# Kernel tuning notes

Hardware: AMD Instinct MI355X
Metric: run time of the kernel (lower is better)

Reference implementation:

```python
"""One inference step of a hybrid autoregressive decoder trunk (DEPTH layers) serving a prompt group and a sample group with the same weights.

Per layer:
  a = RMSNorm(x)*(1+scale1)+shift1                       (adaLN from per-sequence c)
  one combined input projection -> [HGRN2 q,f,i,g | GatedDeltaNet q,k,v,z,beta,a | branch gates a,b]
  HGRN2 branch: gated linear recurrence with state expansion, lower-bounded forget gate, output gate
  GatedDeltaNet branch: causal depthwise conv (width 4) + SiLU on q/k/v, L2-norm q/k, per-head decay, delta rule, gated RMSNorm
  merge = sigmoid(gate_a)*(o_hgrn W_a) + sigmoid(gate_b)*(o_gdn W_b); mix = merge W_o
  x = x + gate1 * RMSNorm(mix)                               (sandwich norm)
  a = RMSNorm(x)*(1+scale2)+shift2; x = x + gate2 * RMSNorm(relu(a W_up)^2 W_down)

Inputs:
  x_prompt (BATCH, SEQ, D_MODEL)            new sequences, positions 0..SEQ-1
  x_sample (DEC_BATCH, DEC_SEQ, D_MODEL)    new tokens at positions PAST_LEN..PAST_LEN+DEC_SEQ-1
  state_hgrn (DEPTH, DEC_BATCH, HG_HEADS, HG_DK, HG_DV)        HGRN2 recurrent state
  state_gdn  (DEPTH, DEC_BATCH, GDN_V_HEADS, GDN_DK, GDN_DV)   gated-delta recurrent state
  cache_conv (DEPTH, DEC_BATCH, CONV_W-1, CONV_CH)             last CONV_W-1 pre-conv q/k/v rows
  c_prompt (BATCH, D_MODEL), c_sample (DEC_BATCH, D_MODEL)     conditioning vectors
  weights with a leading DEPTH axis (lb_logits has DEPTH+1 rows)
Returns the tuple:
  y_prompt (BATCH, SEQ, D_MODEL), y_sample (DEC_BATCH, DEC_SEQ, D_MODEL),
  state_hgrn_prompt (DEPTH, BATCH, HG_HEADS, HG_DK, HG_DV),
  state_gdn_prompt (DEPTH, BATCH, GDN_V_HEADS, GDN_DK, GDN_DV),
  cache_conv_prompt (DEPTH, BATCH, CONV_W-1, CONV_CH),
  state_hgrn_sample (DEPTH, DEC_BATCH, HG_HEADS, HG_DK, HG_DV),
  state_gdn_sample (DEPTH, DEC_BATCH, GDN_V_HEADS, GDN_DK, GDN_DV),
  cache_conv_sample (DEPTH, DEC_BATCH, CONV_W-1, CONV_CH)
"""
import math
import jax
import jax.numpy as jnp
from jax import lax
import numpy as np

D_MODEL = 2048
BATCH = 4
SEQ = 2048
DEPTH = 1
DEC_BATCH = 128
DEC_SEQ = 4

HG_HEADS = 16
HG_DK = 128
HG_DV = 128
HG_CHUNK = 32
GDN_QK_HEADS = 16
GDN_V_HEADS = 32
GDN_DK = 128
GDN_DV = 128
GDN_CHUNK = 64
CONV_W = 4
D_FF = 4 * D_MODEL
NORM_EPS = 1e-6

HG_W = HG_HEADS * HG_DK
HG_VW = HG_HEADS * HG_DV
GDN_QK_W = GDN_QK_HEADS * GDN_DK
GDN_V_W = GDN_V_HEADS * GDN_DV
CONV_CH = 2 * GDN_QK_W + GDN_V_W
GDN_SCALE = GDN_DK ** -0.5
IN_SPLITS = (HG_W, HG_W, HG_VW, HG_VW, GDN_QK_W, GDN_QK_W, GDN_V_W, GDN_V_W, GDN_V_HEADS, GDN_V_HEADS, D_MODEL, D_MODEL)
N_IN = 4 * HG_W + 2 * GDN_QK_W + 2 * GDN_V_W + 2 * GDN_V_HEADS + 2 * D_MODEL


def rmsnorm(x, g):
    x32 = x.astype(jnp.float32)
    return x32 * lax.rsqrt(jnp.mean(x32 * x32, axis=-1, keepdims=True) + NORM_EPS) * g.astype(jnp.float32)


def l2norm(x):
    return x * lax.rsqrt(jnp.sum(x * x, axis=-1, keepdims=True) + NORM_EPS)


def to_chunks(x, C, n):
    B, T = x.shape[0], x.shape[1]
    x = jnp.pad(x, [(0, 0), (0, n * C - T)] + [(0, 0)] * (x.ndim - 2))
    x = x.reshape((B, n, C) + x.shape[2:])
    return jnp.moveaxis(x, (1, 3), (0, 2))


def from_chunks(x, T):
    n, B, H, C, D = x.shape
    x = jnp.moveaxis(x, (0, 2), (1, 3)).reshape(B, n * C, H, D)
    return x[:, :T]


def hgrn2_scan(q, f, inp, S0):
    """HGRN2: S_t = diag(f_t) S_{t-1} + (1-f_t) outer i_t ; o_t = S_t^T q_t (chunkwise, exact per token).
    q, f: (B,T,H,DK); inp: (B,T,H,DV); S0: (B,H,DK,DV)."""
    T = q.shape[1]
    C = min(HG_CHUNK, T)
    n = -(-T // C)
    log_f = jnp.log(f)
    k = 1.0 - f
    qc, gc, kc, ic = [to_chunks(a, C, n) for a in (q, log_f, k, inp)]
    causal = jnp.tril(jnp.ones((C, C), dtype=bool))
    ref = C // 2

    def step(S, xs):
        q_, g_, k_, i_ = xs
        G = jnp.cumsum(g_, axis=2)
        G_ref = G[:, :, ref:ref + 1]
        G_last = G[:, :, C - 1:C]
        A = jnp.einsum('bhtd,bhsd->bhts', q_ * jnp.exp(G - G_ref), k_ * jnp.exp(G_ref - G))
        A = jnp.where(causal, A, 0.0)
        o = (jnp.einsum('bhts,bhsv->bhtv', A, i_)
             + jnp.einsum('bhtd,bhdv->bhtv', q_ * jnp.exp(G), S))
        S = (jnp.exp(G_last[:, :, 0])[..., None] * S
             + jnp.einsum('bhsd,bhsv->bhdv', k_ * jnp.exp(G_last - G), i_))
        return S, o

    S, o = lax.scan(step, S0, (qc, gc, kc, ic))
    return from_chunks(o, T), S


def gdn_scan(q, k, v, log_a, beta, S0):
    """Gated delta rule: S_t = a_t (I - b_t k_t k_t^T) S_{t-1} + b_t k_t v_t^T ; o_t = S_t^T q_t
    (chunkwise WY form, exact per token). q,k: (B,T,H,DK); v: (B,T,H,DV); log_a, beta: (B,T,H)."""
    T = q.shape[1]
    C = min(GDN_CHUNK, T)
    n = -(-T // C)
    qc, kc, vc, gc, bc = [to_chunks(a, C, n) for a in (q, k, v, log_a, beta)]
    incl = jnp.tril(jnp.ones((C, C), dtype=bool))
    strict = jnp.tril(jnp.ones((C, C), dtype=bool), -1)
    eye = jnp.eye(C, dtype=jnp.float32)

    def step(S, xs):
        q_, k_, v_, g_, b_ = xs
        gam = jnp.cumsum(g_, axis=-1)
        L = jnp.exp(jnp.where(incl, gam[..., :, None] - gam[..., None, :], -jnp.inf))
        kb = k_ * b_[..., None]
        A = jnp.where(strict, jnp.einsum('bhtd,bhsd->bhts', kb, k_) * L, 0.0)
        rhs = jnp.concatenate([v_ * b_[..., None], kb * jnp.exp(gam)[..., None]], axis=-1)
        X = lax.linalg.triangular_solve(A + eye, rhs, left_side=True, lower=True, unit_diagonal=True)
        u, w = X[..., :GDN_DV], X[..., GDN_DV:]
        v_new = u - jnp.einsum('bhtd,bhdv->bhtv', w, S)
        attn = jnp.einsum('bhtd,bhsd->bhts', q_, k_) * L
        o = (jnp.einsum('bhtd,bhdv->bhtv', q_ * jnp.exp(gam)[..., None], S)
             + jnp.einsum('bhts,bhsv->bhtv', attn, v_new))
        g_last = gam[..., C - 1:C]
        S = (jnp.exp(g_last)[..., None] * S
             + jnp.einsum('bhsd,bhsv->bhdv', k_ * jnp.exp(g_last - gam)[..., None], v_new))
        return S, o

    S, o = lax.scan(step, S0, (qc, kc, vc, gc, bc))
    return from_chunks(o, T), S


def token_mixer(a, conv_buf, s_hg, s_gdn, lb, w_in, conv_w, A_log, dt_bias,
                hg_norm_g, gdn_norm_g, w_out_hg, w_out_gdn, w_o):
    B, T, _ = a.shape
    f32 = jnp.float32
    proj = jnp.matmul(a, w_in).astype(f32)
    offsets = [int(o) for o in np.cumsum(IN_SPLITS)[:-1]]
    hq, hf, hi, hg, gq, gk, gv, gz, gb, ga, gate_a, gate_b = jnp.split(proj, offsets, axis=-1)

    q_h = jax.nn.silu(hq).reshape(B, T, HG_HEADS, HG_DK)
    f_h = (lb + (1.0 - lb) * jax.nn.sigmoid(hf)).reshape(B, T, HG_HEADS, HG_DK)
    i_h = hi.reshape(B, T, HG_HEADS, HG_DV)
    o_hg, s_hg_new = hgrn2_scan(q_h, f_h, i_h, s_hg.astype(f32))
    o_hg = (rmsnorm(o_hg, hg_norm_g) * jax.nn.silu(hg.reshape(B, T, HG_HEADS, HG_DV))).reshape(B, T, HG_VW)

    u = jnp.concatenate([gq, gk, gv], axis=-1)
    ucat = jnp.concatenate([conv_buf.astype(f32), u], axis=1)
    cw = conv_w.astype(f32)
    conv = cw[0] * ucat[:, 0:T]
    for j in range(1, CONV_W):
        conv = conv + cw[j] * ucat[:, j:j + T]
    conv_buf_new = ucat[:, T:]
    conv = jax.nn.silu(conv)
    cq, ck, cv = jnp.split(conv, [GDN_QK_W, 2 * GDN_QK_W], axis=-1)
    rep = GDN_V_HEADS // GDN_QK_HEADS
    q_g = jnp.repeat(l2norm(cq.reshape(B, T, GDN_QK_HEADS, GDN_DK)), rep, axis=2) * GDN_SCALE
    k_g = jnp.repeat(l2norm(ck.reshape(B, T, GDN_QK_HEADS, GDN_DK)), rep, axis=2)
    v_g = cv.reshape(B, T, GDN_V_HEADS, GDN_DV)
    beta = jax.nn.sigmoid(gb)
    log_a = -jnp.exp(A_log.astype(f32)) * jax.nn.softplus(ga + dt_bias.astype(f32))
    o_gdn, s_gdn_new = gdn_scan(q_g, k_g, v_g, log_a, beta, s_gdn.astype(f32))
    o_gdn = (rmsnorm(o_gdn, gdn_norm_g) * jax.nn.silu(gz.reshape(B, T, GDN_V_HEADS, GDN_DV))).reshape(B, T, GDN_V_W)

    merged = (jax.nn.sigmoid(gate_a) * jnp.matmul(o_hg, w_out_hg)
              + jax.nn.sigmoid(gate_b) * jnp.matmul(o_gdn, w_out_gdn))
    return jnp.matmul(merged, w_o), conv_buf_new, s_hg_new, s_gdn_new


def run_trunk(x, c, conv_buf, st_hg, st_gdn, lb_logits, w_ada, b_ada, norm_g, w_in, conv_w,
              A_log, dt_bias, hg_norm_g, gdn_norm_g, w_out_hg, w_out_gdn, w_o, w_up, w_down):
    f32 = jnp.float32
    lbs = jnp.cumsum(jax.nn.softmax(lb_logits.astype(f32), axis=0), axis=0)
    h = x.astype(f32)
    cs = jax.nn.silu(c.astype(f32))
    new_conv, new_hg, new_gdn = [], [], []
    for l in range(DEPTH):
        mod = jnp.matmul(cs, w_ada[l]) + b_ada[l]
        sh1, sc1, g1, sh2, sc2, g2 = [m[:, None, :] for m in jnp.split(mod, 6, axis=-1)]
        a = rmsnorm(h, norm_g[l, 0]) * (1.0 + sc1) + sh1
        mix, cb, shg, sgd = token_mixer(a, conv_buf[l], st_hg[l], st_gdn[l], lbs[l], w_in[l], conv_w[l],
                                        A_log[l], dt_bias[l], hg_norm_g[l], gdn_norm_g[l],
                                        w_out_hg[l], w_out_gdn[l], w_o[l])
        h = h + g1 * rmsnorm(mix, norm_g[l, 1])
        a = rmsnorm(h, norm_g[l, 2]) * (1.0 + sc2) + sh2
        ff = jnp.matmul(jnp.square(jax.nn.relu(jnp.matmul(a, w_up[l]))), w_down[l])
        h = h + g2 * rmsnorm(ff, norm_g[l, 3])
        new_conv.append(cb)
        new_hg.append(shg)
        new_gdn.append(sgd)
    return h.astype(x.dtype), jnp.stack(new_conv), jnp.stack(new_hg), jnp.stack(new_gdn)


def setup_inputs(seed: int = 0) -> dict:
    key = jax.random.key(seed)
    ks = jax.random.split(key, 24)
    f32 = jnp.float32

    def nrm(k, shape, scale):
        return jax.random.normal(k, shape, f32) * scale

    dt = jnp.exp(jax.random.uniform(ks[14], (DEPTH, GDN_V_HEADS), f32, math.log(1e-3), math.log(1e-1)))
    return {
        "x_prompt": nrm(ks[0], (BATCH, SEQ, D_MODEL), 1.0),
        "x_sample": nrm(ks[1], (DEC_BATCH, DEC_SEQ, D_MODEL), 1.0),
        "state_hgrn": nrm(ks[2], (DEPTH, DEC_BATCH, HG_HEADS, HG_DK, HG_DV), 0.5),
        "state_gdn": nrm(ks[3], (DEPTH, DEC_BATCH, GDN_V_HEADS, GDN_DK, GDN_DV), 0.1),
        "cache_conv": nrm(ks[4], (DEPTH, DEC_BATCH, CONV_W - 1, CONV_CH), 1.0),
        "c_prompt": nrm(ks[5], (BATCH, D_MODEL), 1.0),
        "c_sample": nrm(ks[6], (DEC_BATCH, D_MODEL), 1.0),
        "lb_logits": nrm(ks[7], (DEPTH + 1, HG_W), 0.1),
        "w_ada": nrm(ks[8], (DEPTH, D_MODEL, 6 * D_MODEL), 0.5 * D_MODEL ** -0.5),
        "b_ada": nrm(ks[9], (DEPTH, 6 * D_MODEL), 0.02),
        "norm_g": 1.0 + nrm(ks[10], (DEPTH, 4, D_MODEL), 0.02),
        "w_in": nrm(ks[11], (DEPTH, D_MODEL, N_IN), D_MODEL ** -0.5),
        "conv_w": nrm(ks[12], (DEPTH, CONV_W, CONV_CH), CONV_W ** -0.5),
        "A_log": jnp.log(jax.random.uniform(ks[13], (DEPTH, GDN_V_HEADS), f32, 1.0, 16.0)),
        "dt_bias": dt + jnp.log(-jnp.expm1(-dt)),
        "hg_norm_g": 1.0 + nrm(ks[15], (DEPTH, HG_DV), 0.02),
        "gdn_norm_g": 1.0 + nrm(ks[16], (DEPTH, GDN_DV), 0.02),
        "w_out_hg": nrm(ks[17], (DEPTH, HG_VW, D_MODEL), HG_VW ** -0.5),
        "w_out_gdn": nrm(ks[18], (DEPTH, GDN_V_W, D_MODEL), GDN_V_W ** -0.5),
        "w_o": nrm(ks[19], (DEPTH, D_MODEL, D_MODEL), D_MODEL ** -0.5),
        "w_up": nrm(ks[20], (DEPTH, D_MODEL, D_FF), D_MODEL ** -0.5),
        "w_down": nrm(ks[21], (DEPTH, D_FF, D_MODEL), D_FF ** -0.5),
    }


def reference(x_prompt, x_sample, state_hgrn, state_gdn, cache_conv, c_prompt, c_sample,
              lb_logits, w_ada, b_ada, norm_g, w_in, conv_w, A_log, dt_bias, hg_norm_g, gdn_norm_g,
              w_out_hg, w_out_gdn, w_o, w_up, w_down):
    sdt = state_hgrn.dtype
    zero_conv = jnp.zeros((DEPTH, BATCH, CONV_W - 1, CONV_CH), cache_conv.dtype)
    zero_hg = jnp.zeros((DEPTH, BATCH, HG_HEADS, HG_DK, HG_DV), sdt)
    zero_gdn = jnp.zeros((DEPTH, BATCH, GDN_V_HEADS, GDN_DK, GDN_DV), state_gdn.dtype)
    y_prompt, conv_p, hg_p, gdn_p = run_trunk(
        x_prompt, c_prompt, zero_conv, zero_hg, zero_gdn, lb_logits, w_ada, b_ada, norm_g, w_in, conv_w,
        A_log, dt_bias, hg_norm_g, gdn_norm_g, w_out_hg, w_out_gdn, w_o, w_up, w_down)
    y_sample, conv_s, hg_s, gdn_s = run_trunk(
        x_sample, c_sample, cache_conv, state_hgrn, state_gdn, lb_logits, w_ada, b_ada, norm_g, w_in, conv_w,
        A_log, dt_bias, hg_norm_g, gdn_norm_g, w_out_hg, w_out_gdn, w_o, w_up, w_down)
    return (y_prompt, y_sample,
            hg_p.astype(sdt), gdn_p.astype(state_gdn.dtype), conv_p.astype(cache_conv.dtype),
            hg_s.astype(sdt), gdn_s.astype(state_gdn.dtype), conv_s.astype(cache_conv.dtype))
```

## Files before the change

kernel.hip:

```cpp
#include <hip/hip_runtime.h>
#include <hip/hip_cooperative_groups.h>
#include <cstdio>
#include <cstdint>
namespace cg = cooperative_groups;
__device__ __forceinline__ int lane_id_() { int l; asm volatile("v_mbcnt_lo_u32_b32 %0, -1, 0\n\tv_mbcnt_hi_u32_b32 %0, -1, %0" : "=v"(l)); return l; }
namespace pg8 {
#define PG8_LAS __attribute__((address_space(3)))
typedef unsigned short bf16_t;
typedef short bf16x8 __attribute__((ext_vector_type(8)));
typedef float f32x4 __attribute__((ext_vector_type(4)));
typedef unsigned u32x4 __attribute__((ext_vector_type(4)));
constexpr int BM = 256, BK = 64, HALF = 128, HTB = HALF * BK * 2  , STAGE_BYTES = 8 * HTB, NXCD = 8, WGM = 8;

__host__ __device__ __forceinline__ int lds_byte(int r, int c) { const int st = (r >> 4) * 2 + (c >> 5), rr = r & 15, cc = c & 31, ob = rr * 64 + cc * 2; return st * 1024 + (ob ^ (((ob >> 9) & 1) << 5)); }
__host__ __device__ __forceinline__ void stage_rc(int b, int& R, int& C) { const int st = b / 1024, sb = b % 1024, swz = sb ^ (((sb >> 9) & 1) << 5); R = (st >> 1) * 16 + swz / 64; C = (st & 1) * 32 + (swz % 64) / 2; }
__host__ __device__ __forceinline__ int perm32(int rho) { const int n = rho >> 4, i = rho & 15; return 8 * (i >> 2) + 4 * n + (i & 3); }

struct Unit { int pm, pn, k0, nt, kind; };
struct Gemm { const bf16_t* A; const bf16_t* Bt; int lda, ldb, K; };

struct StaticOrder {
    int nM, nN, nwg, G, c, ntk;
    __host__ __device__ void init(int M, int N, int G_, int c_, int K_) { nM = M / BM; nN = N / BM; nwg = nM * nN; G = G_; c = c_; ntk = K_ / BK; }
    __host__ __device__ bool next(int i, Unit& u) const {
        const long L = (long)i * G + c; if (L >= nwg) return false;
        int wgid = (int)L; { const int q = nwg / NXCD, r = nwg % NXCD, xcd = wgid % NXCD, off = wgid / NXCD; wgid = (xcd < r ? xcd * (q + 1) : r * (q + 1) + (xcd - r) * q) + off; }
        const int nig = WGM * nN, gid = wgid / nig, fm = gid * WGM, gsz = (nM - fm) < WGM ? (nM - fm) : WGM;
        u.pm = fm + ((wgid % nig) % gsz); u.pn = (wgid % nig) / gsz; u.k0 = 0; u.nt = ntk; u.kind = 0; return true;
    }
    __device__ __forceinline__ void a_ready(const Unit&) const {}
    __device__ __forceinline__ void done(const Unit&) const {}
};

__device__ __forceinline__ unsigned cvt_pk_bf16(float lo, float hi) { unsigned r; asm volatile("v_cvt_pk_bf16_f32 %0, %1, %2" : "=v"(r) : "v"(lo), "v"(hi)); return r; }

template <class Epi, class Sched, bool ALIGN_EPI = false, bool SP2 = false>
__device__ __forceinline__ void gemm_phase(PG8_LAS unsigned char* lds, const Gemm g, const Sched& S, const Epi& E, int wid_in) {
    const int wid = wid_in, lane = lane_id_(), tid = wid * 64 + lane, wr = wid >> 2, wc = wid & 3, fr = lane & 15, fq = lane >> 4;
    unsigned voffA[2], voffB[2];
#pragma unroll
    for (int i = 0; i < 2; ++i) { int R, C; stage_rc(tid * 16 + i * 8192, R, C); const int Rb = Epi::PERM ? ((R & ~31) + perm32(R & 31)) : R;
        voffA[i] = (unsigned)(R * g.lda + C) * 2u; voffB[i] = (unsigned)(Rb * g.ldb + C) * 2u; }
    const size_t kstep = (size_t)(BK * 2);
    const size_t hstepA = (size_t)HALF * g.lda * 2, hstepB = (size_t)HALF * g.ldb * 2;
    const size_t tstepA = 2 * hstepA, tstepB = 2 * hstepB;
    const unsigned ldsw = (unsigned)wid * 1024u;
    const int aoff = lds_byte(wr * 64 + fr, fq * 8), boff = lds_byte(wc * 32 + fr, fq * 8);
#define PG8_SA(b, h) (((b) * 2 + (h)) * HTB)
#define PG8_SB(b, h) ((4 + (b) * 2 + (h)) * HTB)
#define PG8_STAGE(bufoff, gbase, voff) do { _Pragma("unroll") for (int _i = 0; _i < 2; ++_i) \
        __builtin_amdgcn_global_load_lds((const unsigned*)((const char*)(gbase) + (voff)[_i]), (PG8_LAS unsigned*)(lds + (bufoff) + ldsw + _i * 8192), 16, 0, 0); } while (0)
#define PG8_LDA(dst, b, h) do { _Pragma("unroll") for (int m = 0; m < 4; ++m) _Pragma("unroll") for (int k = 0; k < 2; ++k) dst[m][k] = *(const PG8_LAS bf16x8*)(lds + PG8_SA(b, h) + aoff + m * 2048 + k * 1024); } while (0)
#define PG8_LDB(dst, b, h) do { _Pragma("unroll") for (int n = 0; n < 2; ++n) _Pragma("unroll") for (int k = 0; k < 2; ++k) dst[n][k] = *(const PG8_LAS bf16x8*)(lds + PG8_SB(b, h) + boff + n * 2048 + k * 1024); } while (0)
#define PG8_MMA(ai, bj, At, Bt) do { __builtin_amdgcn_s_setprio(1); _Pragma("unroll") for (int m = 0; m < 4; ++m) _Pragma("unroll") for (int n = 0; n < 2; ++n) _Pragma("unroll") for (int k = 0; k < 2; ++k) \
        acc[ai][bj][m][n] = __builtin_amdgcn_mfma_f32_16x16x32_bf16(Bt[n][k], At[m][k], acc[ai][bj][m][n], 0, 0, 0); __builtin_amdgcn_s_setprio(0); } while (0)
#define PG8_WAIT_V(n) asm volatile("s_waitcnt vmcnt(" #n ")" ::: "memory")
#define PG8_WAIT_L(n) asm volatile("s_waitcnt lgkmcnt(" #n ")" ::: "memory")
#define PG8_BAR __builtin_amdgcn_s_barrier()
#define PG8_SCHED __builtin_amdgcn_sched_barrier(0)
    Unit cur, nxt; int ui = 0;
    if (!S.next(0, cur)) return;
    f32x4 acc[2][2][4][2];
#pragma unroll
    for (int a = 0; a < 2; ++a)
#pragma unroll
        for (int b = 0; b < 2; ++b)
#pragma unroll
            for (int m = 0; m < 4; ++m)
#pragma unroll
                for (int n = 0; n < 2; ++n) acc[a][b][m][n] = (f32x4){0.f, 0.f, 0.f, 0.f};
    bf16x8 At[4][2], B0[2][2], B1[2][2];
    const char* cA = (const char*)g.A + (size_t)cur.pm * tstepA + (size_t)cur.k0 * 2; const char* cB = (const char*)g.Bt + (size_t)cur.pn * tstepB + (size_t)cur.k0 * 2;
    S.a_ready(cur);
    if constexpr (SP2) {
        PG8_STAGE(PG8_SB(0, 0), cB, voffB); PG8_STAGE(PG8_SB(0, 1), cB + hstepB, voffB); PG8_STAGE(PG8_SA(0, 0), cA, voffA); PG8_STAGE(PG8_SA(0, 1), cA + hstepA, voffA);
        if (wr == 1) PG8_BAR;
        PG8_WAIT_V(2); PG8_BAR;
        PG8_STAGE(PG8_SB(1, 0), cB + kstep, voffB); PG8_STAGE(PG8_SA(1, 0), cA + kstep, voffA); PG8_STAGE(PG8_SB(1, 1), cB + hstepB + kstep, voffB);
        PG8_WAIT_V(6); PG8_BAR;
    } else {
        PG8_STAGE(PG8_SB(0, 0), cB, voffB); PG8_STAGE(PG8_SA(0, 0), cA, voffA); PG8_STAGE(PG8_SB(0, 1), cB + hstepB, voffB); PG8_STAGE(PG8_SA(0, 1), cA + hstepA, voffA);
        if (wr == 1) PG8_BAR;
        PG8_WAIT_V(4); PG8_BAR;
        PG8_STAGE(PG8_SB(1, 0), cB + kstep, voffB); PG8_STAGE(PG8_SA(1, 0), cA + kstep, voffA); PG8_STAGE(PG8_SB(1, 1), cB + hstepB + kstep, voffB);
        PG8_WAIT_V(6); PG8_BAR;
    }
    for (;;) {
        const bool has_next = S.next(ui + 1, nxt);
        const char* nA = has_next ? (const char*)g.A + (size_t)nxt.pm * tstepA + (size_t)nxt.k0 * 2 : cA; const char* nB = has_next ? (const char*)g.Bt + (size_t)nxt.pn * tstepB + (size_t)nxt.k0 * 2 : cB;
        const int nt = cur.nt;
        for (int t = 0; t < nt; t += 2) {
            const bool last = (t == nt - 2);
            const char* a1 = cA + (size_t)(t + 1) * kstep;
            const char* a2 = last ? nA : cA + (size_t)(t + 2) * kstep; const char* b2 = last ? nB : cB + (size_t)(t + 2) * kstep;
            const char* a3 = a2 + kstep; const char* b3 = b2 + kstep;
            if (last && has_next) S.a_ready(nxt);
            if constexpr (SP2) {
            PG8_LDB(B0, 0, 0); PG8_LDB(B1, 0, 1); PG8_SCHED; PG8_LDA(At, 0, 0); PG8_STAGE(PG8_SA(1, 1), a1 + hstepA, voffA);
            PG8_WAIT_V(8); PG8_WAIT_L(0); PG8_BAR; PG8_MMA(0, 0, At, B0); PG8_MMA(0, 1, At, B1); PG8_BAR; PG8_SCHED;
            PG8_LDA(At, 0, 1); PG8_STAGE(PG8_SB(0, 0), b2, voffB); PG8_STAGE(PG8_SB(0, 1), b2 + hstepB, voffB); PG8_STAGE(PG8_SA(0, 0), a2, voffA);
            PG8_WAIT_V(8); PG8_WAIT_L(0); PG8_BAR; PG8_MMA(1, 0, At, B0); PG8_MMA(1, 1, At, B1); PG8_BAR; PG8_SCHED;
            PG8_LDB(B0, 1, 0); PG8_LDB(B1, 1, 1); PG8_SCHED; PG8_LDA(At, 1, 0); PG8_STAGE(PG8_SA(0, 1), a2 + hstepA, voffA);
            PG8_WAIT_V(8); PG8_WAIT_L(0); PG8_BAR; PG8_MMA(0, 0, At, B0); PG8_MMA(0, 1, At, B1); PG8_BAR; PG8_SCHED;
            PG8_LDA(At, 1, 1); PG8_STAGE(PG8_SB(1, 0), b3, voffB); PG8_STAGE(PG8_SB(1, 1), b3 + hstepB, voffB); PG8_STAGE(PG8_SA(1, 0), a3, voffA);
            PG8_WAIT_V(8); PG8_WAIT_L(0); PG8_BAR; PG8_MMA(1, 0, At, B0); PG8_MMA(1, 1, At, B1); PG8_BAR; PG8_SCHED;
            } else {
            PG8_LDB(B0, 0, 0); PG8_SCHED; PG8_LDA(At, 0, 0); PG8_STAGE(PG8_SA(1, 1), a1 + hstepA, voffA);
            PG8_WAIT_L(8); PG8_BAR; PG8_WAIT_L(0); PG8_MMA(0, 0, At, B0); PG8_BAR; PG8_SCHED;
            PG8_LDB(B1, 0, 1); PG8_STAGE(PG8_SB(0, 0), b2, voffB);
            PG8_BAR; PG8_WAIT_L(0); PG8_MMA(0, 1, At, B1); PG8_BAR;
            PG8_LDA(At, 0, 1); PG8_STAGE(PG8_SA(0, 0), a2, voffA);
            PG8_BAR; PG8_WAIT_L(0); PG8_MMA(1, 0, At, B0); PG8_BAR; PG8_SCHED;
            PG8_STAGE(PG8_SB(0, 1), b2 + hstepB, voffB);
            PG8_WAIT_V(6); PG8_BAR; PG8_MMA(1, 1, At, B1); PG8_BAR;
            PG8_LDB(B0, 1, 0); PG8_SCHED; PG8_LDA(At, 1, 0); PG8_STAGE(PG8_SA(0, 1), a2 + hstepA, voffA);
            PG8_WAIT_L(8); PG8_BAR; PG8_WAIT_L(0); PG8_MMA(0, 0, At, B0); PG8_BAR; PG8_SCHED;
            PG8_LDB(B1, 1, 1); PG8_STAGE(PG8_SB(1, 0), b3, voffB);
            PG8_BAR; PG8_WAIT_L(0); PG8_MMA(0, 1, At, B1); PG8_BAR;
            PG8_LDA(At, 1, 1); PG8_STAGE(PG8_SA(1, 0), a3, voffA);
            PG8_BAR; PG8_WAIT_L(0); PG8_MMA(1, 0, At, B0); PG8_BAR; PG8_SCHED;
            PG8_STAGE(PG8_SB(1, 1), b3 + hstepB, voffB);
            PG8_WAIT_V(6); PG8_BAR; PG8_MMA(1, 1, At, B1); PG8_BAR;
            }
        }
        if constexpr (ALIGN_EPI) { if (wr == 0) PG8_BAR; }
        if constexpr (!Epi::AFTER_DRAIN) { E(acc, cur, wr, wc, fr, fq); S.done(cur); }
        if (!has_next) break;
#pragma unroll
        for (int a = 0; a < 2; ++a)
#pragma unroll
            for (int b = 0; b < 2; ++b)
#pragma unroll
                for (int m = 0; m < 4; ++m)
#pragma unroll
                    for (int n = 0; n < 2; ++n) acc[a][b][m][n] = (f32x4){0.f, 0.f, 0.f, 0.f};
        cur = nxt; cA = nA; cB = nB; ++ui;
        if constexpr (ALIGN_EPI) { if (wr == 1) PG8_BAR; }
    }
    PG8_WAIT_V(0);
    if constexpr (!ALIGN_EPI) { if (wr == 0) PG8_BAR; }
    PG8_BAR;
    if constexpr (Epi::AFTER_DRAIN) { E.fused(acc, cur, wr, wc, fr, fq, lds, wid, lane); S.done(cur); }
#undef PG8_SA
#undef PG8_SB
#undef PG8_STAGE
#undef PG8_LDA
#undef PG8_LDB
#undef PG8_MMA
#undef PG8_WAIT_V
#undef PG8_WAIT_L
#undef PG8_BAR
#undef PG8_SCHED
}
}


#define LAS __attribute__((address_space(3)))
typedef unsigned short bf16;
typedef float f32x4 __attribute__((ext_vector_type(4)));
typedef float f32x2 __attribute__((ext_vector_type(2)));
typedef short bf16x8 __attribute__((ext_vector_type(8)));
typedef unsigned u32x4 __attribute__((ext_vector_type(4)));
typedef unsigned u32x2 __attribute__((ext_vector_type(2)));

#ifndef REP_MASK
#define REP_MASK 0
#endif
#define NREP(k) (1 + ((REP_MASK >> (k)) & 1))
constexpr int NWAVES = 8, NTHREADS = 512;
constexpr int DM = 2048, MROWS = 8704, NPROMPT = 8192, NSEQ = 132, SEQ = 2048, DSEQ = 4;
constexpr int N_IN = 24640, N_INP = 24832, CONVCH = 8192, DFF = 8192, NADA = 12288;
constexpr float EPS = 1e-6f;
constexpr int LDS_BYTES = 147456;

enum { I_XP = 0, I_XS, I_SHG, I_SGD, I_CC, I_CP, I_CS, I_LB, I_WADA, I_BADA, I_NG, I_WIN, I_CW, I_ALOG, I_DTB, I_HGN, I_GDN, I_WOHG, I_WOGD, I_WO, I_WUP, I_WDN };
constexpr size_t O_Y = 0, O_HGP = 17825792, O_GDP = 18874368, O_CCP = 20971520, O_HGS = 21069824, O_GDS = 54624256, O_CCS = 121733120, O_END = 124878848;
constexpr size_t MiB = 1u << 20;
constexpr size_t WS_MOD = 1 * MiB, WS_BTOUT = 8 * MiB, WS_BTO = 32 * MiB, WS_BTUP = 40 * MiB, WS_BTDN = 72 * MiB, WS_BTIN = 104 * MiB, WS_A1 = 201 * MiB;
constexpr size_t WS_QHP = 235 * MiB, WS_FP = 267 * MiB, WS_IP = 331 * MiB, WS_UP = 363 * MiB, WS_GH = 491 * MiB, WS_GZ = 525 * MiB, WS_SA = 593 * MiB, WS_SB = 627 * MiB, WS_BL = 661 * MiB;
constexpr size_t WS_QHS = 664 * MiB, WS_FS = 666 * MiB, WS_IS = 670 * MiB, WS_US = 672 * MiB;
constexpr size_t WS_GREC = 680 * MiB, WS_HREC = 104 * MiB, WS_UCS = 218 * MiB, WS_O16 = 235 * MiB;
constexpr size_t WS_OA = 363 * MiB, WS_T1 = 680 * MiB, WS_MG = 748 * MiB, WS_MIX = 782 * MiB, WS_H = 850 * MiB, WS_U2 = 235 * MiB, WS_FF = 782 * MiB;
constexpr size_t WS_SLO = 465 * MiB, WS_SLW = 104 * MiB, WS_SLD = 465 * MiB;
constexpr size_t WS_END = 970 * MiB;

__device__ __forceinline__ unsigned f2bf(float f) { unsigned u = __float_as_uint(f); return (u + 0x7fffu + ((u >> 16) & 1u)) >> 16; }
typedef float f32x2c_t __attribute__((ext_vector_type(2))); typedef __bf16 bf16x2c_t __attribute__((ext_vector_type(2)));
__device__ __forceinline__ unsigned pk2(float lo, float hi) { f32x2c_t v = {lo, hi}; bf16x2c_t b = __builtin_convertvector(v, bf16x2c_t); return __builtin_bit_cast(unsigned, b); }
__device__ __forceinline__ float bf2f(unsigned h) { return __uint_as_float(h << 16); }
__device__ __forceinline__ float bflo(unsigned w) { return __uint_as_float(w << 16); }
__device__ __forceinline__ float bfhi(unsigned w) { return __uint_as_float(w & 0xffff0000u); }
__device__ __forceinline__ float sigmoidf_(float x) { return __builtin_amdgcn_rcpf(1.0f + __expf(-x)); }
__device__ __forceinline__ float siluf_(float x) { return x * sigmoidf_(x); }
__device__ __forceinline__ float wave_sum(float v) {
#pragma unroll
    for (int o = 1; o < 64; o <<= 1) v += __shfl_xor(v, o);
    return v;
}
__device__ __forceinline__ float wave_sum_sw(float v) {
    v += __builtin_bit_cast(float, __builtin_amdgcn_ds_swizzle(__builtin_bit_cast(int, v), (1 << 10) | 0x1f));
    v += __builtin_bit_cast(float, __builtin_amdgcn_ds_swizzle(__builtin_bit_cast(int, v), (2 << 10) | 0x1f));
    v += __builtin_bit_cast(float, __builtin_amdgcn_ds_swizzle(__builtin_bit_cast(int, v), (4 << 10) | 0x1f));
    v += __builtin_bit_cast(float, __builtin_amdgcn_ds_swizzle(__builtin_bit_cast(int, v), (8 << 10) | 0x1f));
    v += __builtin_bit_cast(float, __builtin_amdgcn_ds_swizzle(__builtin_bit_cast(int, v), (16 << 10) | 0x1f));
    return __builtin_bit_cast(float, __builtin_amdgcn_readlane(__builtin_bit_cast(int, v), 0)) + __builtin_bit_cast(float, __builtin_amdgcn_readlane(__builtin_bit_cast(int, v), 32));
}
#define LDS_WAIT() asm volatile("s_waitcnt lgkmcnt(0)" ::: "memory")

struct Args { const float* in[22]; float* out; unsigned char* ws; int ph_lo, ph_hi; };
typedef __attribute__((address_space(4))) const unsigned char* kargp_t;
struct PA {
    kargp_t kp;
    static __device__ __forceinline__ PA get() { PA p; p.kp = (kargp_t)__builtin_amdgcn_kernarg_segment_ptr(); asm volatile("" : "+s"(p.kp)); return p; }
    __device__ __forceinline__ const float* in(int i) const { typedef const float* cfp; return ((__attribute__((address_space(4))) const cfp*)kp)[i]; }
    __device__ __forceinline__ float* out() const { typedef float* fp; return *((__attribute__((address_space(4))) const fp*)(kp + 176)); }
    __device__ __forceinline__ unsigned char* ws() const { typedef unsigned char* up; return *((__attribute__((address_space(4))) const up*)(kp + 184)); }
    __device__ __forceinline__ int ph_lo() const { return *((__attribute__((address_space(4))) const int*)(kp + 192)); }
    __device__ __forceinline__ int ph_hi() const { return *((__attribute__((address_space(4))) const int*)(kp + 196)); }
};
static_assert(sizeof(Args) == 200, "Args layout");
__device__ __forceinline__ bool ph_in(int k) { const PA p = PA::get(); return p.ph_lo() <= k && k < p.ph_hi(); }

template <int MODE> __device__ __forceinline__ float actf(float v) {
    if (MODE == 1) return siluf_(v);
    if (MODE == 2) return sigmoidf_(v);
    if (MODE == 3) { const float r = fmaxf(v, 0.f); return r * r; }
    return v;
}
template <int MODE> __device__ __forceinline__ void tile_store_bf16(const f32x4 (&acc)[2][2][4][2], bf16* base, int ld, int row0, int col0) {
#pragma unroll
    for (int ai = 0; ai < 2; ++ai)
#pragma unroll
        for (int m = 0; m < 4; ++m) {
            bf16* rowp = base + (size_t)(row0 + ai * 128 + m * 16) * ld + col0;
#pragma unroll
            for (int bj = 0; bj < 2; ++bj) {
                const f32x4 v0 = acc[ai][bj][m][0], v1 = acc[ai][bj][m][1];
                u32x4 w;
                w.x = pk2(actf<MODE>(v0[0]), actf<MODE>(v0[1])); w.y = pk2(actf<MODE>(v0[2]), actf<MODE>(v0[3]));
                w.z = pk2(actf<MODE>(v1[0]), actf<MODE>(v1[1])); w.w = pk2(actf<MODE>(v1[2]), actf<MODE>(v1[3]));
                *(u32x4*)(rowp + bj * 128) = w;
            }
        }
}
__device__ __forceinline__ void tile_store_f32(const f32x4 (&acc)[2][2][4][2], float* base, int ld, int row0, int col0) {
#pragma unroll
    for (int ai = 0; ai < 2; ++ai)
#pragma unroll
        for (int m = 0; m < 4; ++m) {
            float* rowp = base + (size_t)(row0 + ai * 128 + m * 16) * ld + col0;
#pragma unroll
            for (int bj = 0; bj < 2; ++bj) { *(f32x4*)(rowp + bj * 128) = acc[ai][bj][m][0]; *(f32x4*)(rowp + bj * 128 + 4) = acc[ai][bj][m][1]; }
        }
}

struct EpiIn {
    static constexpr bool PERM = true, AFTER_DRAIN = false;
    unsigned char* ws; const float *lbl, *alog, *dtb;
    __device__ __forceinline__ void operator()(const f32x4 (&acc)[2][2][4][2], const pg8::Unit& u, int wr, int wc, int fr, int fq) const {
        const int pn = u.pn, row0 = u.pm * 256 + wr * 64 + fr, cl = wc * 32 + 8 * fq;
        const bool smp = u.pm >= 32; const int rowq = smp ? row0 - NPROMPT : row0;
        if (pn >= 8 && pn < 16) {
            const int c0 = (pn - 8) * 256 + cl;
            float lb[2][8];
#pragma unroll
            for (int bj = 0; bj < 2; ++bj)
#pragma unroll
                for (int j = 0; j < 8; ++j) { const int c = c0 + bj * 128 + j; lb[bj][j] = sigmoidf_(lbl[c] - lbl[2048 + c]); }
#pragma unroll
            for (int ai = 0; ai < 2; ++ai)
#pragma unroll
                for (int m = 0; m < 4; ++m) {
                    float* rowp = (float*)(ws + (smp ? WS_FS : WS_FP)) + (size_t)(rowq + ai * 128 + m * 16) * 2048 + c0;
#pragma unroll
                    for (int bj = 0; bj < 2; ++bj) {
                        const f32x4 v0 = acc[ai][bj][m][0], v1 = acc[ai][bj][m][1]; f32x4 o0, o1;
#pragma unroll
                        for (int j = 0; j < 4; ++j) { o0[j] = lb[bj][j] + (1.f - lb[bj][j]) * sigmoidf_(v0[j]); o1[j] = lb[bj][4 + j] + (1.f - lb[bj][4 + j]) * sigmoidf_(v1[j]); }
                        *(f32x4*)(rowp + bj * 128) = o0; *(f32x4*)(rowp + bj * 128 + 4) = o1;
                    }
                }
            return;
        }
        if (pn == 96) {
            if (wc < 2) {
#pragma unroll
                for (int ai = 0; ai < 2; ++ai)
#pragma unroll
                    for (int m = 0; m < 4; ++m) {
                        float* rowp = (float*)(ws + WS_BL) + (size_t)(row0 + ai * 128 + m * 16) * 64 + cl;
                        const f32x4 v0 = acc[ai][0][m][0], v1 = acc[ai][0][m][1]; f32x4 o0, o1;
#pragma unroll
                        for (int j = 0; j < 4; ++j) {
                            if (wc == 0) { o0[j] = sigmoidf_(v0[j]); o1[j] = sigmoidf_(v1[j]); }
                            else { const int h0 = 8 * fq + j, h1 = 8 * fq + 4 + j; const float x0 = v0[j] + dtb[h0], x1 = v1[j] + dtb[h1];
                                   o0[j] = -expf(alog[h0]) * (fmaxf(x0, 0.f) + log1pf(expf(-fabsf(x0)))); o1[j] = -expf(alog[h1]) * (fmaxf(x1, 0.f) + log1pf(expf(-fabsf(x1)))); }
                        }
                        *(f32x4*)(rowp) = o0; *(f32x4*)(rowp + 4) = o1;
                    }
            }
            return;
        }
        size_t boff; int ld, c0, mode, rowb = row0;
        if (pn < 8)       { boff = smp ? WS_QHS : WS_QHP; ld = 2048; c0 = pn * 256; mode = 1; rowb = rowq; }
        else if (pn < 24) { boff = smp ? WS_IS : WS_IP;   ld = 2048; c0 = (pn - 16) * 256; mode = 0; rowb = rowq; }
        else if (pn < 32) { boff = WS_GH; ld = 2048; c0 = (pn - 24) * 256; mode = 1; }
        else if (pn < 64) { boff = smp ? WS_US : WS_UP;   ld = 8192; c0 = (pn - 32) * 256; mode = 0; rowb = rowq; }
        else if (pn < 80) { boff = WS_GZ; ld = 4096; c0 = (pn - 64) * 256; mode = 1; }
        else if (pn < 88) { boff = WS_SA; ld = 2048; c0 = (pn - 80) * 256; mode = 2; }
        else              { boff = WS_SB; ld = 2048; c0 = (pn - 88) * 256; mode = 2; }
        bf16* base = (bf16*)(ws + boff);
        if (mode == 0) tile_store_bf16<0>(acc, base, ld, rowb, c0 + cl);
        else if (mode == 1) tile_store_bf16<1>(acc, base, ld, rowb, c0 + cl);
        else tile_store_bf16<2>(acc, base, ld, rowb, c0 + cl);
    }
};
struct EpiOut1 {
    static constexpr bool PERM = true, AFTER_DRAIN = false;
    float* T1; const bf16* SA;
    __device__ __forceinline__ void operator()(const f32x4 (&acc)[2][2][4][2], const pg8::Unit& u, int wr, int wc, int fr, int fq) const {
        const int row0 = u.pm * 256 + wr * 64 + fr, c0 = u.pn * 256 + wc * 32 + 8 * fq;
#pragma unroll
        for (int ai = 0; ai < 2; ++ai)
#pragma unroll
            for (int m = 0; m < 4; ++m) {
                const size_t ro = (size_t)(row0 + ai * 128 + m * 16) * 2048 + c0;
#pragma unroll
                for (int bj = 0; bj < 2; ++bj) {
                    const u32x4 s = *(const u32x4*)(SA + ro + bj * 128);
                    const f32x4 v0 = acc[ai][bj][m][0], v1 = acc[ai][bj][m][1];
                    f32x4 o0 = {v0[0] * bflo(s.x), v0[1] * bfhi(s.x), v0[2] * bflo(s.y), v0[3] * bfhi(s.y)};
                    f32x4 o1 = {v1[0] * bflo(s.z), v1[1] * bfhi(s.z), v1[2] * bflo(s.w), v1[3] * bfhi(s.w)};
                    *(f32x4*)(T1 + ro + bj * 128) = o0; *(f32x4*)(T1 + ro + bj * 128 + 4) = o1;
                }
            }
    }
};
struct EpiOut2 {
    static constexpr bool PERM = true, AFTER_DRAIN = false;
    const float* T1; const bf16* SB; bf16* MG;
    __device__ __forceinline__ void operator()(const f32x4 (&acc)[2][2][4][2], const pg8::Unit& u, int wr, int wc, int fr, int fq) const {
        const int row0 = u.pm * 256 + wr * 64 + fr, c0 = u.pn * 256 + wc * 32 + 8 * fq;
#pragma unroll
        for (int ai = 0; ai < 2; ++ai)
#pragma unroll
            for (int m = 0; m < 4; ++m) {
                const size_t ro = (size_t)(row0 + ai * 128 + m * 16) * 2048 + c0;
#pragma unroll
                for (int bj = 0; bj < 2; ++bj) {
                    const u32x4 s = *(const u32x4*)(SB + ro + bj * 128);
                    const f32x4 t0 = *(const f32x4*)(T1 + ro + bj * 128), t1 = *(const f32x4*)(T1 + ro + bj * 128 + 4);
                    const f32x4 v0 = acc[ai][bj][m][0], v1 = acc[ai][bj][m][1];
                    u32x4 w;
                    w.x = pk2(t0[0] + v0[0] * bflo(s.x), t0[1] + v0[1] * bfhi(s.x)); w.y = pk2(t0[2] + v0[2] * bflo(s.y), t0[3] + v0[3] * bfhi(s.y));
                    w.z = pk2(t1[0] + v1[0] * bflo(s.z), t1[1] + v1[1] * bfhi(s.z)); w.w = pk2(t1[2] + v1[2] * bflo(s.w), t1[3] + v1[3] * bfhi(s.w));
                    *(u32x4*)(MG + ro + bj * 128) = w;
                }
            }
    }
};
struct EpiF32 {
    static constexpr bool PERM = true, AFTER_DRAIN = false;
    float* O; int ld;
    __device__ __forceinline__ void operator()(const f32x4 (&acc)[2][2][4][2], const pg8::Unit& u, int wr, int wc, int fr, int fq) const {
        tile_store_f32(acc, O, ld, u.pm * 256 + wr * 64 + fr, u.pn * 256 + wc * 32 + 8 * fq);
    }
};
struct EpiRelu2 {
    static constexpr bool PERM = true, AFTER_DRAIN = false;
    bf16* O; int ld;
    __device__ __forceinline__ void operator()(const f32x4 (&acc)[2][2][4][2], const pg8::Unit& u, int wr, int wc, int fr, int fq) const {
        tile_store_bf16<3>(acc, O, ld, u.pm * 256 + wr * 64 + fr, u.pn * 256 + wc * 32 + 8 * fq);
    }
};

struct TailOrder {
    pg8::StaticOrder so; int c, npass, k0a, nta, k0b, ntb;
    __device__ __forceinline__ void init(int G_, int c_, int npass_, int k0a_, int nta_, int k0b_, int ntb_) { so.init(NPROMPT, 2048, G_, c_, 2048); c = c_; npass = npass_; k0a = k0a_; nta = nta_; k0b = k0b_; ntb = ntb_; }
    __device__ __forceinline__ bool next(int i, pg8::Unit& u) const {
        if (i < npass) { so.next(0, u); u.k0 = i ? k0b : k0a; u.nt = i ? ntb : nta; u.kind = i; return true; }
        const int j = i - npass; if (j >= npass) return false;
        const int tile = c & 15, sl = c >> 4, nts = (j ? ntb : nta) >> 4;
        u.pm = 32 + (tile >> 3); u.pn = tile & 7; u.nt = nts; u.k0 = (j ? k0b : k0a) + sl * nts * 64; u.kind = (2 + j) | (sl << 8); return true;
    }
    __device__ __forceinline__ void a_ready(const pg8::Unit&) const {}
    __device__ __forceinline__ void done(const pg8::Unit&) const {}
};
struct EpiOutC {
    static constexpr bool PERM = true, AFTER_DRAIN = false;
    float* T1; const bf16* SA; const bf16* SB; bf16* MG; float* SL;
    __device__ __forceinline__ void operator()(const f32x4 (&acc)[2][2][4][2], const pg8::Unit& u, int wr, int wc, int fr, int fq) const {
        const int kind = u.kind & 255, sl = u.kind >> 8, row0 = u.pm * 256 + wr * 64 + fr, c0 = u.pn * 256 + wc * 32 + 8 * fq;
        const bf16* GT = (kind & 1) ? SB : SA;
        float* slab = SL + (size_t)(((kind & 1) * 16 + sl) * 512) * 2048;
#pragma unroll
        for (int ai = 0; ai < 2; ++ai)
#pragma unroll
            for (int m = 0; m < 4; ++m) {
                const int row = row0 + ai * 128 + m * 16; const size_t ro = (size_t)row * 2048 + c0;
#pragma unroll
                for (int bj = 0; bj < 2; ++bj) {
                    const u32x4 g = *(const u32x4*)(GT + ro + bj * 128);
                    const f32x4 v0 = acc[ai][bj][m][0], v1 = acc[ai][bj][m][1];
                    f32x4 o0 = {v0[0] * bflo(g.x), v0[1] * bfhi(g.x), v0[2] * bflo(g.y), v0[3] * bfhi(g.y)};
                    f32x4 o1 = {v1[0] * bflo(g.z), v1[1] * bfhi(g.z), v1[2] * bflo(g.w), v1[3] * bfhi(g.w)};
                    if (kind == 0) { *(f32x4*)(T1 + ro + bj * 128) = o0; *(f32x4*)(T1 + ro + bj * 128 + 4) = o1; }
                    else if (kind == 1) { const f32x4 t0 = *(const f32x4*)(T1 + ro + bj * 128), t1 = *(const f32x4*)(T1 + ro + bj * 128 + 4);
                        *(u32x4*)(MG + ro + bj * 128) = (u32x4){pk2(t0[0] + o0[0], t0[1] + o0[1]), pk2(t0[2] + o0[2], t0[3] + o0[3]), pk2(t1[0] + o1[0], t1[1] + o1[1]), pk2(t1[2] + o1[2], t1[3] + o1[3])}; }
                    else { float* d = slab + (size_t)(row - NPROMPT) * 2048 + c0 + bj * 128; *(f32x4*)d = o0; *(f32x4*)(d + 4) = o1; }
                }
            }
    }
};
struct EpiF32S {
    static constexpr bool PERM = true, AFTER_DRAIN = false;
    float* O; float* SL;
    __device__ __forceinline__ void operator()(const f32x4 (&acc)[2][2][4][2], const pg8::Unit& u, int wr, int wc, int fr, int fq) const {
        const int kind = u.kind & 255, sl = u.kind >> 8, row0 = u.pm * 256 + wr * 64 + fr, c0 = u.pn * 256 + wc * 32 + 8 * fq;
        if (kind == 0) tile_store_f32(acc, O, 2048, row0, c0);
        else tile_store_f32(acc, SL + (size_t)(sl * 512) * 2048, 2048, row0 - NPROMPT, c0);
    }
};

__device__ __forceinline__ void transpose_item(const float* W, int N, bf16* WT, int ldk, int k0, int n0, int nrow0, LAS float* scr, int lane) {
#pragma unroll 8
    for (int i = 0; i < 32; ++i) { const int kk = 2 * i + (lane >> 5); scr[kk * 33 + (lane & 31)] = W[(size_t)(k0 + kk) * N + n0 + (lane & 31)]; }
    LDS_WAIT(); asm volatile("" ::: "memory");
    const int c = lane & 7;
#pragma unroll
    for (int j = 0; j < 4; ++j) { const int n = (lane >> 3) + 8 * j; const LAS float* s = scr + (8 * c) * 33 + n;
        u32x4 o; o.x = pk2(s[0 * 33], s[1 * 33]); o.y = pk2(s[2 * 33], s[3 * 33]); o.z = pk2(s[4 * 33], s[5 * 33]); o.w = pk2(s[6 * 33], s[7 * 33]);
        *(u32x4*)(WT + (size_t)(nrow0 + n) * ldk + k0 + 8 * c) = o; }
    LDS_WAIT(); asm volatile("" ::: "memory");
}
__device__ __forceinline__ void mod_item(const PA& a, LAS unsigned char* lds, int cb, int tid, int wid, int lane) {
    constexpr int AST = 264;
    LAS bf16* As = (LAS bf16*)lds;
    const float* cp = a.in(I_CP); const float* cs = a.in(I_CS); const float* W = a.in(I_WADA); const float* bada = a.in(I_BADA);
    float* mod = (float*)(a.ws() + WS_MOD);
    const int nt = wid & 3, mh = wid >> 2, fr = lane & 15, fq = lane >> 4, n = cb * 64 + nt * 16 + fr;
    f32x4 acc[5];
#pragma unroll
    for (int i = 0; i < 5; ++i) acc[i] = (f32x4){0.f, 0.f, 0.f, 0.f};
    for (int kc = 0; kc < 8; ++kc) {
        __syncthreads();
        for (int e = tid; e < 144 * 64; e += NTHREADS) {
            const int s = e >> 6, q = e & 63; u32x2 w = {0u, 0u};
            if (s < NSEQ) { const float* src = (s < 4 ? cp + (size_t)s * 2048 : cs + (size_t)(s - 4) * 2048) + kc * 256 + q * 4; const f32x4 x = *(const f32x4*)src;
                w.x = pk2(siluf_(x[0]), siluf_(x[1])); w.y = pk2(siluf_(x[2]), siluf_(x[3])); }
            *(LAS u32x2*)(As + s * AST + q * 4) = w;
        }
        __syncthreads();
#pragma unroll 2
        for (int ks = 0; ks < 8; ++ks) {
            const int k0 = kc * 256 + ks * 32 + 8 * fq;
            bf16x8 b;
#pragma unroll
            for (int j = 0; j < 8; ++j) b[j] = (short)f2bf(W[(size_t)(k0 + j) * NADA + n]);
#pragma unroll
            for (int i = 0; i < 5; ++i) {
                const int mt = mh * 5 + i;
                if (mt < 9) { const bf16x8 av = *(const LAS bf16x8*)(As + (mt * 16 + fr) * AST + ks * 32 + 8 * fq);
                    acc[i] = __builtin_amdgcn_mfma_f32_16x16x32_bf16(av, b, acc[i], 0, 0, 0); }
            }
        }
    }
    const float bb = bada[n];
#pragma unroll
    for (int i = 0; i < 5; ++i)
#pragma unroll
        for (int r = 0; r < 4; ++r) { const int s = (mh * 5 + i) * 16 + 4 * fq + r; if (s < NSEQ) mod[(size_t)s * NADA + n] = acc[i][r] + bb; }
}

__device__ __forceinline__ const float* xrow_ptr(const PA& a, int row) { return row < NPROMPT ? a.in(I_XP) + (size_t)row * DM : a.in(I_XS) + (size_t)(row - NPROMPT) * DM; }
__device__ __forceinline__ int seq_of_row(int row) { return row < NPROMPT ? (row >> 11) : 4 + ((row - NPROMPT) >> 2); }

__device__ __forceinline__ float ldg_agent(const float* p) { return __hip_atomic_load(p, __ATOMIC_RELAXED, __HIP_MEMORY_SCOPE_AGENT); }
__device__ __forceinline__ float xhalf_sum(float v) { return v + __shfl_xor(v, 32); }
__device__ __forceinline__ void hgrn_item(const PA& a, LAS float* wl, int b, int h, int quarter, int lane, float (&S)[64]) {
    const bf16* Qh = (const bf16*)(a.ws() + WS_QHS); const float* F = (const float*)(a.ws() + WS_FS); const bf16* Ih = (const bf16*)(a.ws() + WS_IS);
    bf16* O16 = (bf16*)(a.ws() + WS_O16);
    const int c = lane & 31, hh = lane >> 5, dv = quarter * 32 + c;
    const unsigned sidx = (unsigned)((b * 16 + h) * 128 + 64 * hh) * 128u + dv;
    LAS float* qs = wl; LAS float* fs = wl + 128;
#pragma unroll 1
    for (int t = 0; t < DSEQ; ++t) {
        const unsigned ro = (unsigned)(b * DSEQ + t) * 2048u + h * 128;
        const float q0 = bf2f(Qh[ro + lane]), q1 = bf2f(Qh[ro + 64 + lane]), f0 = F[ro + lane], f1 = F[ro + 64 + lane], iv = bf2f(Ih[ro + dv]);
        qs[lane] = q0; qs[64 + lane] = q1; fs[lane] = f0; fs[64 + lane] = f1;
        float o0 = 0.f, o1 = 0.f, o2 = 0.f, o3 = 0.f;
#pragma unroll
        for (int j4 = 0; j4 < 16; ++j4) {
            const f32x4 q4 = *(const LAS f32x4*)(qs + 64 * hh + 4 * j4), f4 = *(const LAS f32x4*)(fs + 64 * hh + 4 * j4);
            S[4 * j4 + 0] = fmaf(f4[0], S[4 * j4 + 0] - iv, iv); o0 = fmaf(q4[0], S[4 * j4 + 0], o0);
            S[4 * j4 + 1] = fmaf(f4[1], S[4 * j4 + 1] - iv, iv); o1 = fmaf(q4[1], S[4 * j4 + 1], o1);
            S[4 * j4 + 2] = fmaf(f4[2], S[4 * j4 + 2] - iv, iv); o2 = fmaf(q4[2], S[4 * j4 + 2], o2);
            S[4 * j4 + 3] = fmaf(f4[3], S[4 * j4 + 3] - iv, iv); o3 = fmaf(q4[3], S[4 * j4 + 3], o3);
        }
        const float o = xhalf_sum((o0 + o1) + (o2 + o3));
        if (hh == 0) O16[(unsigned)(NPROMPT + b * DSEQ + t) * 6144u + h * 128 + dv] = (bf16)(pk2(o, 0.f) & 0xffffu);
    }
    float* so = a.out() + O_HGS + sidx;
#pragma unroll
    for (int j = 0; j < 64; ++j) so[j * 128] = S[j];
}
__device__ __forceinline__ void gdn_item(const PA& a, LAS float* wl, int b, int vh, int quarter, int lane, float (&S)[64]) {
    const bf16* UC = (const bf16*)(a.ws() + WS_UCS); const float* BL = (const float*)(a.ws() + WS_BL);
    bf16* O16 = (bf16*)(a.ws() + WS_O16);
    const int c = lane & 31, hh = lane >> 5, dv = quarter * 32 + c, qh = vh >> 1;
    const unsigned sidx = (unsigned)((b * 32 + vh) * 128 + 64 * hh) * 128u + dv;
    LAS float* qs = wl; LAS float* ks = wl + 128;
#pragma unroll 1
    for (int t = 0; t < DSEQ; ++t) {
        const unsigned ro = (unsigned)(b * DSEQ + t) * 8192u + qh * 128, rv = (unsigned)(b * DSEQ + t) * 8192u + 4096 + vh * 128, rb = (unsigned)(NPROMPT + b * DSEQ + t) * 64u + vh;
        const float q0 = bf2f(UC[ro + lane]), q1 = bf2f(UC[ro + 64 + lane]), k0 = bf2f(UC[ro + 2048 + lane]), k1 = bf2f(UC[ro + 2048 + 64 + lane]), vv = bf2f(UC[rv + dv]);
        const float beta = ldg_agent(BL + rb), al = __expf(ldg_agent(BL + rb + 32));
        qs[lane] = q0; qs[64 + lane] = q1; ks[lane] = k0; ks[64 + lane] = k1;
        const float qk = wave_sum_sw(q0 * k0 + q1 * k1);
        float c0 = 0.f, c1 = 0.f, c2 = 0.f, c3 = 0.f, o0 = 0.f, o1 = 0.f, o2 = 0.f, o3 = 0.f;
#pragma unroll
        for (int j4 = 0; j4 < 16; ++j4) {
            const f32x4 k4 = *(const LAS f32x4*)(ks + 64 * hh + 4 * j4), q4 = *(const LAS f32x4*)(qs + 64 * hh + 4 * j4);
            c0 = fmaf(k4[0], S[4 * j4 + 0], c0); c1 = fmaf(k4[1], S[4 * j4 + 1], c1); c2 = fmaf(k4[2], S[4 * j4 + 2], c2); c3 = fmaf(k4[3], S[4 * j4 + 3], c3);
            o0 = fmaf(q4[0], S[4 * j4 + 0], o0); o1 = fmaf(q4[1], S[4 * j4 + 1], o1); o2 = fmaf(q4[2], S[4 * j4 + 2], o2); o3 = fmaf(q4[3], S[4 * j4 + 3], o3);
        }
        const float kS = xhalf_sum((c0 + c1) + (c2 + c3)), qS = xhalf_sum((o0 + o1) + (o2 + o3));
        const float dlt = beta * (vv - al * kS);
#pragma unroll
        for (int j4 = 0; j4 < 16; ++j4) {
            const f32x4 k4 = *(const LAS f32x4*)(ks + 64 * hh + 4 * j4);
            S[4 * j4 + 0] = fmaf(k4[0], dlt, al * S[4 * j4 + 0]); S[4 * j4 + 1] = fmaf(k4[1], dlt, al * S[4 * j4 + 1]);
            S[4 * j4 + 2] = fmaf(k4[2], dlt, al * S[4 * j4 + 2]); S[4 * j4 + 3] = fmaf(k4[3], dlt, al * S[4 * j4 + 3]);
        }
        if (hh == 0) O16[(unsigned)(NPROMPT + b * DSEQ + t) * 6144u + 2048 + vh * 128 + dv] = (bf16)(pk2(fmaf(al, qS, qk * dlt), 0.f) & 0xffffu);
    }
    float* so = a.out() + O_GDS + sidx;
#pragma unroll
    for (int j = 0; j < 64; ++j) so[j * 128] = S[j];
}

typedef float f32x16 __attribute__((ext_vector_type(16)));
typedef float f32x2_t __attribute__((ext_vector_type(2))); typedef __bf16 bf16x2_t __attribute__((ext_vector_type(2)));
#define MFMA32(a, b, c) __builtin_amdgcn_mfma_f32_32x32x16_bf16((a), (b), (c), 0, 0, 0)
__device__ __forceinline__ unsigned cvtpk(float lo, float hi) { f32x2_t v = {lo, hi}; bf16x2_t b = __builtin_convertvector(v, bf16x2_t); return __builtin_bit_cast(unsigned, b); }
__device__ __forceinline__ int crow_(int i, int h) { return (i & 3) + 8 * (i >> 2) + 4 * h; }
template <int S> __device__ __forceinline__ bf16x8 pack_acc(const f32x16& x) {
    u32x4 p; p.x = cvtpk(x[8 * S + 0], x[8 * S + 1]); p.y = cvtpk(x[8 * S + 2], x[8 * S + 3]); p.z = cvtpk(x[8 * S + 4], x[8 * S + 5]); p.w = cvtpk(x[8 * S + 6], x[8 * S + 7]);
    return __builtin_bit_cast(bf16x8, p);
}
__device__ __forceinline__ u32x4 afrag_rows(const LAS bf16* img, int stride, int row, int kt, int h) {
    const LAS u32x2* p = (const LAS u32x2*)(img + row * stride + 16 * kt + 4 * h);
    const u32x2 lo = p[0], hi = p[2];
    return (u32x4){lo.x, lo.y, hi.x, hi.y};
}
__device__ __forceinline__ u32x4 afrag_rows_scaled(const LAS bf16* img, int stride, int row, int kt, int h, float sc) {
    const u32x4 w = afrag_rows(img, stride, row, kt, h);
    return (u32x4){cvtpk(bflo(w.x) * sc, bfhi(w.x) * sc), cvtpk(bflo(w.y) * sc, bfhi(w.y) * sc), cvtpk(bflo(w.z) * sc, bfhi(w.z) * sc), cvtpk(bflo(w.w) * sc, bfhi(w.w) * sc)};
}
__device__ __forceinline__ int kidx_(int kt, int h, int j) { return 16 * kt + 8 * (j >> 2) + 4 * h + (j & 3); }

constexpr int GREC_BYTES = 73984;
constexpr int GR_W = 0, GR_Q = 16384, GR_K = 32768, GR_A = 49152, GR_U = 57344, GR_DEC = 73728, GR_IMG = 57344;
constexpr int HREC_BYTES = 57856;
constexpr int HR_Q = 0, HR_K = 16384, HR_A = 32768, HR_I = 40960, HR_DEC = 57344, HR_IMG = 57856;

constexpr int GP_QS = 0, GP_KS = 17408, GP_VS = 34816, GP_BG = 69632, GP_KK = 73728, GP_QK = 90368, GP_AS = 107008, GP_XL = 0, GP_ATT = 73728;
constexpr int GP_ST = 136, GP_XST = 264, GP_AST = 68, GP_KST = 65, GP_TST = 72;
__device__ __forceinline__ void gdn_prep_unit(const PA& a, LAS unsigned char* lds, int u, int tid, int wid, int lane) {
    asm volatile("" : "+v"(tid), "+v"(lane));
    unsigned char* ws = a.ws();
    const int b = u >> 9, qh = (u >> 5) & 15, c = u & 31;
    const bf16* UP = (const bf16*)(ws + WS_UP); const float* BL = (const float*)(ws + WS_BL); const float* cw = a.in(I_CW);
    LAS bf16* QS = (LAS bf16*)(lds + GP_QS); LAS bf16* KS = (LAS bf16*)(lds + GP_KS); LAS bf16* VS = (LAS bf16*)(lds + GP_VS);
    LAS float* BG = (LAS float*)(lds + GP_BG);
    LAS float* KKs = (LAS float*)(lds + GP_KK); LAS float* QKs = (LAS float*)(lds + GP_QK); LAS float* AS = (LAS float*)(lds + GP_AS);
    LAS bf16* XL = (LAS bf16*)(lds + GP_XL); LAS bf16* ATT = (LAS bf16*)(lds + GP_ATT);
    const int row0 = b * SEQ + c * 64;
    unsigned char* rec0 = ws + WS_GREC + (size_t)((b * 32 + 2 * qh) * 32 + c) * GREC_BYTES;
    for (int r0_ = 0; r0_ < NREP(20); ++r0_) {
        const int cg = tid & 31, rb = tid >> 5, t0 = 4 * rb;
        const int ch0 = cg < 8 ? qh * 128 + cg * 16 : (cg < 16 ? 2048 + qh * 128 + (cg - 8) * 16 : 4096 + (2 * qh) * 128 + (cg - 16) * 16);
        f32x4 wt[4][4];
#pragma unroll
        for (int j = 0; j < 4; ++j) { const f32x4* wp = (const f32x4*)(cw + (size_t)j * CONVCH + ch0); wt[j][0] = wp[0]; wt[j][1] = wp[1]; wt[j][2] = wp[2]; wt[j][3] = wp[3]; }
        u32x4 rw[7][2];
#pragma unroll
        for (int q = 0; q < 7; ++q) {
            if (c * 64 + t0 - 3 + q >= 0) { const u32x4* src = (const u32x4*)(UP + (size_t)(row0 + t0 - 3 + q) * CONVCH + ch0); rw[q][0] = src[0]; rw[q][1] = src[1]; }
            else { rw[q][0] = (u32x4){0u, 0u, 0u, 0u}; rw[q][1] = (u32x4){0u, 0u, 0u, 0u}; }
        }
#pragma unroll
        for (int i = 0; i < 4; ++i) {
            float x[16];
#pragma unroll
            for (int e = 0; e < 16; ++e) x[e] = 0.f;
#pragma unroll
            for (int j = 0; j < 4; ++j) {
                const u32x4 w0 = rw[i + j][0], w1 = rw[i + j][1];
                x[0] = fmaf(wt[j][0][0], bflo(w0.x), x[0]); x[1] = fmaf(wt[j][0][1], bfhi(w0.x), x[1]); x[2] = fmaf(wt[j][0][2], bflo(w0.y), x[2]); x[3] = fmaf(wt[j][0][3], bfhi(w0.y), x[3]);
                x[4] = fmaf(wt[j][1][0], bflo(w0.z), x[4]); x[5] = fmaf(wt[j][1][1], bfhi(w0.z), x[5]); x[6] = fmaf(wt[j][1][2], bflo(w0.w), x[6]); x[7] = fmaf(wt[j][1][3], bfhi(w0.w), x[7]);
                x[8] = fmaf(wt[j][2][0], bflo(w1.x), x[8]); x[9] = fmaf(wt[j][2][1], bfhi(w1.x), x[9]); x[10] = fmaf(wt[j][2][2], bflo(w1.y), x[10]); x[11] = fmaf(wt[j][2][3], bfhi(w1.y), x[11]);
                x[12] = fmaf(wt[j][3][0], bflo(w1.z), x[12]); x[13] = fmaf(wt[j][3][1], bfhi(w1.z), x[13]); x[14] = fmaf(wt[j][3][2], bflo(w1.w), x[14]); x[15] = fmaf(wt[j][3][3], bfhi(w1.w), x[15]);
            }
            float ss = 0.f;
#pragma unroll
            for (int e = 0; e < 16; ++e) { x[e] = siluf_(x[e]); ss = fmaf(x[e], x[e], ss); }
            ss += __shfl_xor(ss, 1); ss += __shfl_xor(ss, 2); ss += __shfl_xor(ss, 4);
            float r = 1.f;
            if (cg < 16) { r = rsqrtf(ss + EPS); if (cg < 8) r *= 0.08838834764831845f; }
            u32x4 o0, o1;
            o0.x = cvtpk(x[0] * r, x[1] * r); o0.y = cvtpk(x[2] * r, x[3] * r); o0.z = cvtpk(x[4] * r, x[5] * r); o0.w = cvtpk(x[6] * r, x[7] * r);
            o1.x = cvtpk(x[8] * r, x[9] * r); o1.y = cvtpk(x[10] * r, x[11] * r); o1.z = cvtpk(x[12] * r, x[13] * r); o1.w = cvtpk(x[14] * r, x[15] * r);
            LAS bf16* img = cg < 8 ? QS + cg * 16 : (cg < 16 ? KS + (cg - 8) * 16 : VS + ((cg - 16) >> 3) * (64 * GP_ST) + ((cg - 16) & 7) * 16);
            LAS u32x4* dst = (LAS u32x4*)(img + (t0 + i) * GP_ST);
            dst[0] = o0; dst[1] = o1;
        }
        if (tid < 256) { const int vhh = tid >> 7, k = (tid >> 6) & 1, tt = tid & 63;
            BG[k * 128 + vhh * 64 + tt] = BL[(size_t)(row0 + tt) * 64 + k * 32 + 2 * qh + vhh]; }
    }
    __syncthreads(); asm volatile("" : "+v"(tid), "+v"(lane));
    if (wid < 2) {
        float g = BG[128 + wid * 64 + lane];
#pragma unroll
        for (int o = 1; o < 64; o <<= 1) { const float v = __shfl_up(g, o); if (lane >= o) g += v; }
        const float g63 = __shfl(g, 63);
        BG[256 + wid * 64 + lane] = g; BG[384 + wid * 64 + lane] = __expf(g); BG[512 + wid * 64 + lane] = __expf(g63 - g);
        if (lane == 63) *(float*)(rec0 + (size_t)wid * 32 * GREC_BYTES + GR_DEC) = __expf(g63);
    }
    {
        const int m = wid >> 2, rt = (wid >> 1) & 1, ct = wid & 1, r = lane & 31, h = lane >> 5;
        const LAS bf16* Am = (m ? QS : KS) + (32 * rt + r) * GP_ST + 8 * h; const LAS bf16* Bm = KS + (32 * ct + r) * GP_ST + 8 * h;
        f32x16 acc;
#pragma unroll
        for (int i = 0; i < 16; ++i) acc[i] = 0.f;
#pragma unroll
        for (int kt = 0; kt < 8; ++kt) acc = MFMA32(*(const LAS bf16x8*)(Am + 16 * kt), *(const LAS bf16x8*)(Bm + 16 * kt), acc);
        LAS float* dst = (m ? QKs : KKs) + 32 * ct + r;
#pragma unroll
        for (int i = 0; i < 16; ++i) dst[(32 * rt + crow_(i, h)) * GP_KST] = acc[i];
    }
    __syncthreads(); asm volatile("" : "+v"(tid), "+v"(lane));
    float att[16];
    for (int r2_ = 0; r2_ < NREP(23); ++r2_) {
        const int vhh = tid >> 8, e = tid & 255;
        const LAS float* bet = BG + vhh * 64; const LAS float* gam = BG + 256 + vhh * 64;
#pragma unroll
        for (int n = 0; n < 16; ++n) {
            const int idx = e + 256 * n, t = idx >> 6, s = idx & 63;
            const float L = (t >= s) ? __expf(gam[t] - gam[s]) : 0.f;
            AS[(vhh * 64 + t) * GP_AST + s] = (t > s) ? bet[t] * KKs[t * GP_KST + s] * L : 0.f;
            att[n] = -QKs[t * GP_KST + s] * L;
        }
#pragma unroll
        for (int n = 0; n < 4; ++n) {
            const int task = tid + 512 * n, vh2 = task >> 10, f = (task >> 6) & 15, l = task & 63, rt = f >> 3, kt = f & 7, r = l & 31, h = l >> 5;
            const u32x4 w = afrag_rows_scaled(QS, GP_ST, 32 * rt + r, kt, h, BG[384 + vh2 * 64 + 32 * rt + r]);
            *(u32x4*)(rec0 + (size_t)vh2 * 32 * GREC_BYTES + GR_Q + (f * 64 + l) * 16) = w;
        }
#pragma unroll
        for (int n = 0; n < 4; ++n) {
            const int task = tid + 512 * n, vh2 = task >> 10, f = (task >> 6) & 15, l = task & 63, dt = f >> 2, ts = f & 3, r = l & 31, h = l >> 5;
            float v[8];
#pragma unroll
            for (int j = 0; j < 8; ++j) { const int tok = kidx_(ts, h, j); v[j] = -bf2f(KS[tok * GP_ST + 32 * dt + r]) * BG[512 + vh2 * 64 + tok]; }
            *(u32x4*)(rec0 + (size_t)vh2 * 32 * GREC_BYTES + GR_K + (f * 64 + l) * 16) = (u32x4){cvtpk(v[0], v[1]), cvtpk(v[2], v[3]), cvtpk(v[4], v[5]), cvtpk(v[6], v[7])};
        }
    }
    __syncthreads(); asm volatile("" : "+v"(tid), "+v"(lane));
    {
        const int vhh = tid >> 8, e = tid & 255;
#pragma unroll
        for (int n = 0; n < 16; ++n) { const int idx = e + 256 * n, t = idx >> 6, s = idx & 63; ATT[(vhh * 64 + t) * GP_TST + s] = (bf16)(cvtpk(att[n], 0.f) & 0xffffu); }
    }
    float X[64];
    for (int r3_ = 0; r3_ < NREP(21); ++r3_) {
        const int vhh = tid >> 8, cc = tid & 255;
        {
            const LAS float* bet = BG + vhh * 64; const LAS float* eg = BG + 384 + vhh * 64;
            const LAS bf16* src = (cc < 128) ? (VS + vhh * (64 * GP_ST) + cc) : (KS + (cc - 128));
            const bool isw = cc >= 128;
#pragma unroll
            for (int t = 0; t < 64; ++t) { const float bt = bet[t] * (isw ? eg[t] : 1.f); X[t] = bf2f(src[t * GP_ST]) * bt; }
        }
        __syncthreads();
#define GDN_SOLVE_QUARTER(QQ, S4LO) \
        _Pragma("unroll 1") for (int tb = 4 * (QQ); tb < 4 * (QQ) + 4; ++tb) { \
            float rr[4]; \
            _Pragma("unroll") for (int j = 4 * (QQ); j < 4 * (QQ) + 4; ++j) if (j == tb) { rr[0] = X[4 * j]; rr[1] = X[4 * j + 1]; rr[2] = X[4 * j + 2]; rr[3] = X[4 * j + 3]; } \
            const LAS float* ar = AS + (vhh * 64 + 4 * tb) * GP_AST; \
            _Pragma("unroll") for (int s4 = (S4LO); s4 < 4 * (QQ) + 4; ++s4) { \
                if (s4 < 4 * (QQ) || s4 < tb) { \
                    const f32x4 a0 = *(const LAS f32x4*)(ar + 4 * s4), a1 = *(const LAS f32x4*)(ar + GP_AST + 4 * s4), a2 = *(const LAS f32x4*)(ar + 2 * GP_AST + 4 * s4), a3 = *(const LAS f32x4*)(ar + 3 * GP_AST + 4 * s4); \
                    _Pragma("unroll") for (int e = 0; e < 4; ++e) { const float x = X[4 * s4 + e]; rr[0] = fmaf(-a0[e], x, rr[0]); rr[1] = fmaf(-a1[e], x, rr[1]); rr[2] = fmaf(-a2[e], x, rr[2]); rr[3] = fmaf(-a3[e], x, rr[3]); } \
                } \
                if ((s4 & 1) == 1) asm volatile("" : "+v"(ar) : "v"(rr[0])); \
            } \
            const f32x4 d1 = *(const LAS f32x4*)(ar + GP_AST + 4 * tb), d2 = *(const LAS f32x4*)(ar + 2 * GP_AST + 4 * tb), d3 = *(const LAS f32x4*)(ar + 3 * GP_AST + 4 * tb); \
            rr[1] = fmaf(-d1[0], rr[0], rr[1]); \
            rr[2] = fmaf(-d2[0], rr[0], rr[2]); rr[2] = fmaf(-d2[1], rr[1], rr[2]); \
            rr[3] = fmaf(-d3[0], rr[0], rr[3]); rr[3] = fmaf(-d3[1], rr[1], rr[3]); rr[3] = fmaf(-d3[2], rr[2], rr[3]); \
            _Pragma("unroll") for (int j = 4 * (QQ); j < 4 * (QQ) + 4; ++j) if (j == tb) { X[4 * j] = rr[0]; X[4 * j + 1] = rr[1]; X[4 * j + 2] = rr[2]; X[4 * j + 3] = rr[3]; } \
        }
        GDN_SOLVE_QUARTER(0, 0) GDN_SOLVE_QUARTER(1, 0)
        const float sg = (cc < 128) ? -1.f : 1.f;
#pragma unroll
        for (int t = 0; t < 32; ++t) XL[(vhh * 64 + t) * GP_XST + cc] = (bf16)(cvtpk(X[t] * sg, 0.f) & 0xffffu);
        __syncthreads();
        {
            const int r = lane & 31, h = lane >> 5, ct0 = 2 * (wid & 3);
            f32x16 Pe, Po;
#pragma unroll
            for (int i = 0; i < 16; ++i) { Pe[i] = 0.f; Po[i] = 0.f; }
#pragma unroll
            for (int ks = 0; ks < 2; ++ks) {
                const LAS float* ap = AS + (vhh * 64 + 32 + r) * GP_AST + 16 * ks + 8 * h;
                const f32x4 a0 = *(const LAS f32x4*)ap, a1 = *(const LAS f32x4*)(ap + 4);
                const u32x4 au = {cvtpk(a0[0], a0[1]), cvtpk(a0[2], a0[3]), cvtpk(a1[0], a1[1]), cvtpk(a1[2], a1[3])};
                const LAS bf16* bp = XL + (vhh * 64 + 16 * ks + 8 * h) * GP_XST + 32 * ct0 + r;
                unsigned be[4], bo[4];
#pragma unroll
                for (int j2 = 0; j2 < 4; ++j2) { be[j2] = (unsigned)bp[(2 * j2) * GP_XST] | ((unsigned)bp[(2 * j2 + 1) * GP_XST] << 16); bo[j2] = (unsigned)bp[(2 * j2) * GP_XST + 32] | ((unsigned)bp[(2 * j2 + 1) * GP_XST + 32] << 16); }
                Pe = MFMA32(__builtin_bit_cast(bf16x8, au), __builtin_bit_cast(bf16x8, ((u32x4){be[0], be[1], be[2], be[3]})), Pe);
                Po = MFMA32(__builtin_bit_cast(bf16x8, au), __builtin_bit_cast(bf16x8, ((u32x4){bo[0], bo[1], bo[2], bo[3]})), Po);
            }
#pragma unroll
            for (int i = 0; i < 16; ++i) {
                const float xe = __shfl_xor(Pe[i], 32), xo = __shfl_xor(Po[i], 32);
                const float pa = h ? xo : Pe[i], pb = h ? Po[i] : xe;
                const int ra = 32 + (i & 3) + 8 * (i >> 2);
                X[ra] = fmaf(-sg, pa, X[ra]); X[ra + 4] = fmaf(-sg, pb, X[ra + 4]);
            }
        }
        GDN_SOLVE_QUARTER(2, 8) GDN_SOLVE_QUARTER(3, 8)
#undef GDN_SOLVE_QUARTER
#pragma unroll
        for (int t = 32; t < 64; ++t) XL[(vhh * 64 + t) * GP_XST + cc] = (bf16)(cvtpk(X[t] * sg, 0.f) & 0xffffu);
    }
    __syncthreads(); asm volatile("" : "+v"(tid), "+v"(lane));
    for (int r4_ = 0; r4_ < NREP(22); ++r4_) {
#pragma unroll
        for (int n = 0; n < 4; ++n) {
            const int task = tid + 512 * n, vh2 = task >> 10, f = (task >> 6) & 15, l = task & 63, rt = f >> 3, kt = f & 7, r = l & 31, h = l >> 5;
            const u32x4 w = afrag_rows(XL + vh2 * (64 * GP_XST) + 128, GP_XST, 32 * rt + r, kt, h);
            *(u32x4*)(rec0 + (size_t)vh2 * 32 * GREC_BYTES + GR_W + (f * 64 + l) * 16) = w;
        }
#pragma unroll
        for (int n = 0; n < 2; ++n) {
            const int task = tid + 512 * n, vh2 = task >> 9, f = (task >> 6) & 7, l = task & 63, slab = f >> 1, rt = f & 1, r = l & 31, h = l >> 5;
            const LAS bf16* src = XL + (vh2 * 64 + 32 * rt) * GP_XST + 32 * slab + r;
            unsigned w[8];
#pragma unroll
            for (int i2 = 0; i2 < 8; ++i2) w[i2] = (unsigned)src[crow_(2 * i2, h) * GP_XST] | ((unsigned)src[crow_(2 * i2 + 1, h) * GP_XST] << 16);
            u32x4* dst = (u32x4*)(rec0 + (size_t)vh2 * 32 * GREC_BYTES + GR_U + (f * 64 + l) * 32);
            dst[0] = (u32x4){w[0], w[1], w[2], w[3]}; dst[1] = (u32x4){w[4], w[5], w[6], w[7]};
        }
#pragma unroll
        for (int n = 0; n < 2; ++n) {
            const int task = tid + 512 * n, vh2 = task >> 9, f = (task >> 6) & 7, l = task & 63, rt = f >> 2, ts = f & 3, r = l & 31, h = l >> 5;
            const u32x4 w = afrag_rows(ATT + vh2 * (64 * GP_TST), GP_TST, 32 * rt + r, ts, h);
            *(u32x4*)(rec0 + (size_t)vh2 * 32 * GREC_BYTES + GR_A + (f * 64 + l) * 16) = w;
        }
    }
    __syncthreads(); asm volatile("" : "+v"(tid), "+v"(lane));
}

constexpr int HP_QT = 0, HP_KT = 17408, HP_QH = 34816, HP_KH = 52224, HP_IS = 69632, HP_GS = 87040, HP_AT = 90112;
__device__ __forceinline__ void hgrn_prep_unit(const PA& a, LAS unsigned char* lds, int u, int tid, int wid, int lane) {
    asm volatile("" : "+v"(tid), "+v"(lane));
    unsigned char* ws = a.ws();
    const int b = u >> 9, hd = (u >> 5) & 15, c = u & 31;
    const bf16* QhP = (const bf16*)(ws + WS_QHP); const float* FP = (const float*)(ws + WS_FP); const bf16* IP = (const bf16*)(ws + WS_IP);
    LAS bf16* QT = (LAS bf16*)(lds + HP_QT); LAS bf16* KT = (LAS bf16*)(lds + HP_KT); LAS bf16* QH = (LAS bf16*)(lds + HP_QH); LAS bf16* KH = (LAS bf16*)(lds + HP_KH);
    LAS bf16* IS = (LAS bf16*)(lds + HP_IS); LAS float* GS = (LAS float*)(lds + HP_GS); LAS bf16* AT = (LAS bf16*)(lds + HP_AT);
    const int row0 = b * SEQ + c * 64;
    unsigned char* rec = ws + WS_HREC + (size_t)((b * 16 + hd) * 32 + c) * HREC_BYTES;
    {
        const int d = tid & 127, tq = tid >> 7;
        float G[16], qv[16], kv[16];
        const size_t base = (size_t)(row0 + 16 * tq) * 2048 + hd * 128 + d;
        float run = 0.f;
#pragma unroll
        for (int j = 0; j < 16; ++j) { const float f = FP[base + (size_t)j * 2048]; run += __logf(f); G[j] = run; kv[j] = 1.f - f; qv[j] = bf2f(QhP[base + (size_t)j * 2048]);
            IS[(16 * tq + j) * GP_ST + d] = IP[base + (size_t)j * 2048]; }
        GS[256 + tq * 128 + d] = run;
        __syncthreads(); asm volatile("" : "+v"(tid), "+v"(lane));
        float off = 0.f;
#pragma unroll
        for (int q = 0; q < 3; ++q) if (q < tq) off += GS[256 + q * 128 + d];
        if (tq == 2) GS[128 + d] = off + G[0];
        if (tq == 3) { const float g63 = off + G[15]; GS[d] = g63; *(float*)(rec + HR_DEC + d * 4) = __expf(g63); }
        __syncthreads(); asm volatile("" : "+v"(tid), "+v"(lane));
        const float gref = GS[128 + d], g63 = GS[d];
#pragma unroll
        for (int j = 0; j < 16; ++j) {
            const float g = off + G[j]; const int t = 16 * tq + j;
            QT[t * GP_ST + d] = (bf16)(cvtpk(qv[j] * __expf(g - gref), 0.f) & 0xffffu);
            KT[t * GP_ST + d] = (bf16)(cvtpk(kv[j] * __expf(gref - g), 0.f) & 0xffffu);
            QH[t * GP_ST + d] = (bf16)(cvtpk(qv[j] * __expf(g), 0.f) & 0xffffu);
            KH[t * GP_ST + d] = (bf16)(cvtpk(kv[j] * __expf(g63 - g), 0.f) & 0xffffu);
        }
    }
    __syncthreads(); asm volatile("" : "+v"(tid), "+v"(lane));
    if (wid < 4) {
        const int rt = wid >> 1, ct = wid & 1, r = lane & 31, h = lane >> 5;
        const LAS bf16* Am = QT + (32 * rt + r) * GP_ST + 8 * h; const LAS bf16* Bm = KT + (32 * ct + r) * GP_ST + 8 * h;
        f32x16 acc;
#pragma unroll
        for (int i = 0; i < 16; ++i) acc[i] = 0.f;
#pragma unroll
        for (int kt = 0; kt < 8; ++kt) acc = MFMA32(*(const LAS bf16x8*)(Am + 16 * kt), *(const LAS bf16x8*)(Bm + 16 * kt), acc);
#pragma unroll
        for (int i = 0; i < 16; ++i) { const int t = 32 * rt + crow_(i, h), s = 32 * ct + r; AT[t * GP_TST + s] = (bf16)(cvtpk(t >= s ? acc[i] : 0.f, 0.f) & 0xffffu); }
    } else {
        const int t2 = tid - 256;
#pragma unroll
        for (int n = 0; n < 4; ++n) { const int task = t2 + 256 * n, f = task >> 6, l = task & 63, rt = f >> 3, kt = f & 7, r = l & 31, h = l >> 5;
            *(u32x4*)(rec + HR_Q + (f * 64 + l) * 16) = afrag_rows(QH, GP_ST, 32 * rt + r, kt, h); }
    }
    __syncthreads(); asm volatile("" : "+v"(tid), "+v"(lane));
    {
#pragma unroll
        for (int n = 0; n < 2; ++n) {
            const int task = tid + 512 * n, f = task >> 6, l = task & 63, dt = f >> 2, ts = f & 3, r = l & 31, h = l >> 5;
            unsigned short v[8];
#pragma unroll
            for (int j = 0; j < 8; ++j) v[j] = KH[kidx_(ts, h, j) * GP_ST + 32 * dt + r];
            *(u32x4*)(rec + HR_K + (f * 64 + l) * 16) = (u32x4){(unsigned)v[0] | ((unsigned)v[1] << 16), (unsigned)v[2] | ((unsigned)v[3] << 16), (unsigned)v[4] | ((unsigned)v[5] << 16), (unsigned)v[6] | ((unsigned)v[7] << 16)};
        }
#pragma unroll
        for (int n = 0; n < 2; ++n) {
            const int task = tid + 512 * n, f = task >> 6, l = task & 63, slab = f >> 2, ts = f & 3, r = l & 31, h = l >> 5;
            unsigned short v[8];
#pragma unroll
            for (int j = 0; j < 8; ++j) v[j] = IS[kidx_(ts, h, j) * GP_ST + 32 * slab + r];
            *(u32x4*)(rec + HR_I + (f * 64 + l) * 16) = (u32x4){(unsigned)v[0] | ((unsigned)v[1] << 16), (unsigned)v[2] | ((unsigned)v[3] << 16), (unsigned)v[4] | ((unsigned)v[5] << 16), (unsigned)v[6] | ((unsigned)v[7] << 16)};
        }
        {
            const int f = tid >> 6, l = tid & 63, rt = f >> 2, ts = f & 3, r = l & 31, h = l >> 5;
            *(u32x4*)(rec + HR_A + (f * 64 + l) * 16) = afrag_rows(AT, GP_TST, 32 * rt + r, ts, h);
        }
    }
    __syncthreads(); asm volatile("" : "+v"(tid), "+v"(lane));
}

template <int NP> __device__ __forceinline__ void stage_image(LAS unsigned char* lds, const unsigned char* rec, unsigned nbytes, int tid) {
    unsigned off0 = (unsigned)tid * 16u; asm volatile("" : "+v"(off0));
    u32x4 v[NP];
#pragma unroll
    for (int i = 0; i < NP; ++i) { if (i * (NTHREADS * 16) + (NTHREADS * 16) <= (int)nbytes || off0 + i * (NTHREADS * 16) < nbytes) v[i] = *(const u32x4*)(rec + i * (NTHREADS * 16) + off0); }
    __syncthreads();
#pragma unroll
    for (int i = 0; i < NP; ++i) { if (i * (NTHREADS * 16) + (NTHREADS * 16) <= (int)nbytes || off0 + i * (NTHREADS * 16) < nbytes) *(LAS u32x4*)(lds + i * (NTHREADS * 16) + off0) = v[i]; }
    __syncthreads();
}
#define LFRAG(off) (*(const LAS bf16x8*)(lb + (off)))
__device__ __forceinline__ void gdn_seq_block(const PA& a, LAS unsigned char* lds, int u, int tid, int wid, int lane) {
    unsigned char* ws = a.ws();
    const int b = u >> 5, vh = u & 31, slab = wid;
    LAS unsigned char* lb = lds;
    bf16* O16 = (bf16*)(ws + WS_O16);
    f32x16 S[4];
#pragma unroll
    for (int d = 0; d < 4; ++d)
#pragma unroll
        for (int i = 0; i < 16; ++i) S[d][i] = 0.f;
    for (int c = 0; c < 32; ++c) {
        const unsigned char* rec = ws + WS_GREC + (size_t)((b * 32 + vh) * 32 + c) * GREC_BYTES;
        stage_image<7>(lds, rec, GR_IMG, tid);
        asm volatile("" : "+v"(lane));
        const int r = lane & 31, h = lane >> 5;
        if (wid < 4) {
            const float dec = ldg_agent((const float*)(rec + GR_DEC));
            f32x16 P1[2], P2[2];
#pragma unroll
            for (int rt = 0; rt < 2; ++rt) {
                const u32x4* up = (const u32x4*)(rec + GR_U + ((slab * 2 + rt) * 64 + lane) * 32);
                const u32x4 u0 = up[0], u1 = up[1];
                P1[rt][0] = bflo(u0.x); P1[rt][1] = bfhi(u0.x); P1[rt][2] = bflo(u0.y); P1[rt][3] = bfhi(u0.y); P1[rt][4] = bflo(u0.z); P1[rt][5] = bfhi(u0.z); P1[rt][6] = bflo(u0.w); P1[rt][7] = bfhi(u0.w);
                P1[rt][8] = bflo(u1.x); P1[rt][9] = bfhi(u1.x); P1[rt][10] = bflo(u1.y); P1[rt][11] = bfhi(u1.y); P1[rt][12] = bflo(u1.z); P1[rt][13] = bfhi(u1.z); P1[rt][14] = bflo(u1.w); P1[rt][15] = bfhi(u1.w);
#pragma unroll
                for (int i = 0; i < 16; ++i) P2[rt][i] = 0.f;
            }
#pragma unroll
            for (int d = 0; d < 4; ++d) {
                const bf16x8 b0 = pack_acc<0>(S[d]), b1 = pack_acc<1>(S[d]);
#pragma unroll
                for (int rt = 0; rt < 2; ++rt) {
                    P1[rt] = MFMA32(LFRAG(GR_W + ((rt * 8 + 2 * d) * 64 + lane) * 16), b0, P1[rt]);     P2[rt] = MFMA32(LFRAG(GR_Q + ((rt * 8 + 2 * d) * 64 + lane) * 16), b0, P2[rt]);
                    P1[rt] = MFMA32(LFRAG(GR_W + ((rt * 8 + 2 * d + 1) * 64 + lane) * 16), b1, P1[rt]); P2[rt] = MFMA32(LFRAG(GR_Q + ((rt * 8 + 2 * d + 1) * 64 + lane) * 16), b1, P2[rt]);
                }
                __builtin_amdgcn_sched_barrier(0);
            }
            const bf16x8 bv0 = pack_acc<0>(P1[0]), bv1 = pack_acc<1>(P1[0]), bv2 = pack_acc<0>(P1[1]), bv3 = pack_acc<1>(P1[1]);
#pragma unroll
            for (int rt = 0; rt < 2; ++rt) {
                P2[rt] = MFMA32(LFRAG(GR_A + ((rt * 4 + 0) * 64 + lane) * 16), bv0, P2[rt]); P2[rt] = MFMA32(LFRAG(GR_A + ((rt * 4 + 1) * 64 + lane) * 16), bv1, P2[rt]);
                P2[rt] = MFMA32(LFRAG(GR_A + ((rt * 4 + 2) * 64 + lane) * 16), bv2, P2[rt]); P2[rt] = MFMA32(LFRAG(GR_A + ((rt * 4 + 3) * 64 + lane) * 16), bv3, P2[rt]);
                __builtin_amdgcn_sched_barrier(0);
            }
            {
                bf16* op = O16 + (size_t)(b * SEQ + c * 64) * 6144 + 2048 + vh * 128 + 32 * slab + r;
#pragma unroll
                for (int rt = 0; rt < 2; ++rt)
#pragma unroll
                    for (int i = 0; i < 16; ++i) op[(size_t)(32 * rt + crow_(i, h)) * 6144] = (bf16)(cvtpk(P2[rt][i], 0.f) & 0xffffu);
            }
#pragma unroll
            for (int d = 0; d < 4; ++d) {
#pragma unroll
                for (int i = 0; i < 16; ++i) S[d][i] *= dec;
                S[d] = MFMA32(LFRAG(GR_K + ((d * 4 + 0) * 64 + lane) * 16), bv0, S[d]); S[d] = MFMA32(LFRAG(GR_K + ((d * 4 + 1) * 64 + lane) * 16), bv1, S[d]);
                S[d] = MFMA32(LFRAG(GR_K + ((d * 4 + 2) * 64 + lane) * 16), bv2, S[d]); S[d] = MFMA32(LFRAG(GR_K + ((d * 4 + 3) * 64 + lane) * 16), bv3, S[d]);
                __builtin_amdgcn_sched_barrier(0);
            }
        }
    }
    if (wid < 4) {
        asm volatile("" : "+v"(lane)); const int r = lane & 31, h = lane >> 5;
        float* so = a.out() + O_GDP + (size_t)((b * 32 + vh) * 128) * 128 + 32 * slab + r;
#pragma unroll
        for (int d = 0; d < 4; ++d)
#pragma unroll
            for (int i = 0; i < 16; ++i) so[(size_t)(32 * d + crow_(i, h)) * 128] = S[d][i];
    }
    __syncthreads();
}
__device__ __forceinline__ void hgrn_seq_block(const PA& a, LAS unsigned char* lds, int u, int tid, int wid, int lane) {
    unsigned char* ws = a.ws();
    const int b = u >> 4, hd = u & 15, slab = wid;
    LAS unsigned char* lb = lds;
    bf16* O16 = (bf16*)(ws + WS_O16);
    f32x16 S[4];
#pragma unroll
    for (int d = 0; d < 4; ++d)
#pragma unroll
        for (int i = 0; i < 16; ++i) S[d][i] = 0.f;
    for (int c = 0; c < 32; ++c) {
        stage_image<8>(lds, ws + WS_HREC + (size_t)((b * 16 + hd) * 32 + c) * HREC_BYTES, HR_IMG, tid);
        asm volatile("" : "+v"(lane));
        const int r = lane & 31, h = lane >> 5;
        if (wid < 4) {
            f32x16 o[2];
#pragma unroll
            for (int rt = 0; rt < 2; ++rt)
#pragma unroll
                for (int i = 0; i < 16; ++i) o[rt][i] = 0.f;
#pragma unroll
            for (int d = 0; d < 4; ++d) {
                const bf16x8 b0 = pack_acc<0>(S[d]), b1 = pack_acc<1>(S[d]);
#pragma unroll
                for (int rt = 0; rt < 2; ++rt) { o[rt] = MFMA32(LFRAG(HR_Q + ((rt * 8 + 2 * d) * 64 + lane) * 16), b0, o[rt]); o[rt] = MFMA32(LFRAG(HR_Q + ((rt * 8 + 2 * d + 1) * 64 + lane) * 16), b1, o[rt]); }
                __builtin_amdgcn_sched_barrier(0);
            }
            const bf16x8 i0 = LFRAG(HR_I + ((slab * 4 + 0) * 64 + lane) * 16), i1 = LFRAG(HR_I + ((slab * 4 + 1) * 64 + lane) * 16), i2 = LFRAG(HR_I + ((slab * 4 + 2) * 64 + lane) * 16), i3 = LFRAG(HR_I + ((slab * 4 + 3) * 64 + lane) * 16);
#pragma unroll
            for (int rt = 0; rt < 2; ++rt) {
                o[rt] = MFMA32(LFRAG(HR_A + ((rt * 4 + 0) * 64 + lane) * 16), i0, o[rt]); o[rt] = MFMA32(LFRAG(HR_A + ((rt * 4 + 1) * 64 + lane) * 16), i1, o[rt]);
                o[rt] = MFMA32(LFRAG(HR_A + ((rt * 4 + 2) * 64 + lane) * 16), i2, o[rt]); o[rt] = MFMA32(LFRAG(HR_A + ((rt * 4 + 3) * 64 + lane) * 16), i3, o[rt]);
                __builtin_amdgcn_sched_barrier(0);
            }
            {
                bf16* op = O16 + (size_t)(b * SEQ + c * 64) * 6144 + hd * 128 + 32 * slab + r;
#pragma unroll
                for (int rt = 0; rt < 2; ++rt)
#pragma unroll
                    for (int i = 0; i < 16; ++i) op[(size_t)(32 * rt + crow_(i, h)) * 6144] = (bf16)(cvtpk(o[rt][i], 0.f) & 0xffffu);
            }
            const LAS float* dec = (const LAS float*)(lb + HR_DEC);
#pragma unroll
            for (int d = 0; d < 4; ++d) {
#pragma unroll
                for (int i4 = 0; i4 < 4; ++i4) { const f32x4 dv = *(const LAS f32x4*)(dec + 32 * d + 8 * i4 + 4 * h);
#pragma unroll
                    for (int e = 0; e < 4; ++e) S[d][4 * i4 + e] *= dv[e]; }
                S[d] = MFMA32(LFRAG(HR_K + ((d * 4 + 0) * 64 + lane) * 16), i0, S[d]); S[d] = MFMA32(LFRAG(HR_K + ((d * 4 + 1) * 64 + lane) * 16), i1, S[d]);
                S[d] = MFMA32(LFRAG(HR_K + ((d * 4 + 2) * 64 + lane) * 16), i2, S[d]); S[d] = MFMA32(LFRAG(HR_K + ((d * 4 + 3) * 64 + lane) * 16), i3, S[d]);
                __builtin_amdgcn_sched_barrier(0);
            }
        }
    }
    if (wid < 4) {
        asm volatile("" : "+v"(lane)); const int r = lane & 31, h = lane >> 5;
        float* so = a.out() + O_HGP + (size_t)((b * 16 + hd) * 128) * 128 + 32 * slab + r;
#pragma unroll
        for (int d = 0; d < 4; ++d)
#pragma unroll
            for (int i = 0; i < 16; ++i) so[(size_t)(32 * d + crow_(i, h)) * 128] = S[d][i];
    }
    __syncthreads();
}

#define XB_TMO      128
#define XB_XCNT(j)  (256  + 64 * (j))
#define XB_XSUB(j)  (1280 + 64 * (j))
#define XB_XGEN(j)  (2304 + 64 * (j))
#define XB_TOP      3328
#define XB_TOPGEN   3392
#define XCD_BAR_WORDS 3456
#define XB_SPIN_CAP (1u << 18)
__device__ __forceinline__ unsigned xb_ld(unsigned* p)              { return __hip_atomic_load(p, __ATOMIC_RELAXED, __HIP_MEMORY_SCOPE_AGENT); }
__device__ __forceinline__ unsigned xb_add(unsigned* p, unsigned v) { return __hip_atomic_fetch_add(p, v, __ATOMIC_RELAXED, __HIP_MEMORY_SCOPE_AGENT); }
__device__ __forceinline__ unsigned xb_xcc_id() { return (unsigned)__builtin_amdgcn_s_getreg((3 << 11) | 20) & 0xFu; }
#define XB_SPIN(cond, bar) do { unsigned _sp = 0; while (cond) { __builtin_amdgcn_s_sleep(1); \
    if ((++_sp & 255u) == 0u) { if (xb_ld(&(bar)[XB_TMO])) break; if (_sp > XB_SPIN_CAP) { atomicAdd(&(bar)[XB_TMO], 1u); break; } } } } while (0)
__device__ __forceinline__ void xcd_barrier_complete(unsigned* bar, unsigned x, unsigned G, unsigned& nloc, unsigned& nx) {
    unsigned sum, cnt, mine, sp = 0u;
    for (;;) {
        sum = 0u; cnt = 0u; mine = 0u;
#pragma unroll
        for (unsigned j = 0; j < 16; ++j) { const unsigned c = xb_ld(&bar[XB_XCNT(j)]); sum += c; cnt += (c > 0u) ? 1u : 0u; mine = (j == x) ? c : mine; }
        if (sum == G) break;
        __builtin_amdgcn_s_sleep(1);
        if ((++sp & 255u) == 0u) { if (xb_ld(&bar[XB_TMO])) break; if (sp > XB_SPIN_CAP) { atomicAdd(&bar[XB_TMO], 1u); break; } }
    }
    nloc = mine > 0u ? mine : 1u; nx = cnt > 0u ? cnt : 1u;
}
__device__ __forceinline__ void xcd_barrier(unsigned* bar, unsigned x, volatile LAS unsigned* st, int tid, unsigned G) {
    asm volatile("s_waitcnt vmcnt(0)" ::: "memory");
    __syncthreads();
    if (tid == 0) {
        __builtin_amdgcn_s_waitcnt(0);
        unsigned nloc = st[0], nx = st[1];
        if (nloc == 0u) { xcd_barrier_complete(bar, x, G, nloc, nx); st[0] = nloc; st[1] = nx; }
        const unsigned old = xb_add(&bar[XB_XSUB(x)], 1u);
        const unsigned gen = old / nloc;
        if (old + 1u == (gen + 1u) * nloc) {
            __builtin_amdgcn_fence(__ATOMIC_RELEASE, "agent");
            asm volatile("s_waitcnt vmcnt(0)" ::: "memory");
            const unsigned og = xb_add(&bar[XB_TOP], 1u);
            const unsigned tg = og / nx;
            if (og + 1u == (tg + 1u) * nx) xb_add(&bar[XB_TOPGEN], 1u);
            else XB_SPIN(xb_ld(&bar[XB_TOPGEN]) == tg, bar);
            __builtin_amdgcn_fence(__ATOMIC_ACQUIRE, "agent");
            xb_add(&bar[XB_XGEN(x)], 1u);
            asm volatile("s_waitcnt vmcnt(0)" ::: "memory");
        } else {
            XB_SPIN(xb_ld(&bar[XB_XGEN(x)]) == gen, bar);
            __builtin_amdgcn_fence(__ATOMIC_ACQUIRE, "agent");
            asm volatile("s_waitcnt vmcnt(0)" ::: "memory");
        }
    }
    __syncthreads();
}
constexpr int CW_WORK = 64;
constexpr int CW_BAR = 4096;
constexpr size_t CTL_ZERO_BYTES = 65536;
constexpr int LDS_ST_OFF = LDS_BYTES - 64;

__global__ void __launch_bounds__(NTHREADS, 2) fwd(Args args_unused) {
    extern __shared__ __attribute__((aligned(16))) unsigned char lds_raw[];
    LAS unsigned char* lds = (LAS unsigned char*)lds_raw;
    const int wid = __builtin_amdgcn_readfirstlane(threadIdx.x >> 6);
    const int G = gridDim.x, bx = blockIdx.x;
    const int vcu = (G % 8 == 0) ? (bx % 8) * (G / 8) + bx / 8 : bx;
    const int gw = vcu * NWAVES + wid, NGW = G * NWAVES;
    volatile LAS unsigned* bst = (volatile LAS unsigned*)(lds + LDS_ST_OFF);
    const unsigned xcc = xb_xcc_id();
    { const PA a0 = PA::get(); const int l0 = lane_id_(); if (wid == 0 && l0 < 2) bst[l0] = 0u;
      if (a0.ph_hi() - a0.ph_lo() > 1 && wid == 0 && l0 == 0) (void)xb_add((unsigned*)a0.ws() + CW_BAR + XB_XCNT(xcc), 1u); }
    __syncthreads();
#ifndef PH_MASK
#define PH_MASK 0xffff
#endif
#define IN(k) (((PH_MASK >> (k)) & 1) && ph_in(k))
#define SEAM(k) do { if (IN(k) && IN((k) + 1)) { if ((k) == 0) cg::this_grid().sync(); \
    else { const PA ab = PA::get(); xcd_barrier((unsigned*)ab.ws() + CW_BAR, xcc, bst, wid * 64 + lane_id_(), (unsigned)G); } } } while (0)

    if (IN(0)) for (int rep_ = 0; rep_ < NREP(0); ++rep_) { if (rep_) { const PA ab = PA::get(); xcd_barrier((unsigned*)ab.ws() + CW_BAR, xcc, bst, wid * 64 + lane_id_(), (unsigned)G); }
        const PA a = PA::get(); unsigned char* ws = a.ws(); const int lane = lane_id_(), tid = wid * 64 + lane; (void)tid;
        for (int cb = vcu; cb < NADA / 64; cb += G) mod_item(a, lds, cb, tid, wid, lane);
        __syncthreads();
        LAS float* scr = (LAS float*)(lds + wid * 16384);
        constexpr int I0 = 32 * 770, I1 = 32 * 64, I2 = 64 * 64, I3 = 32 * 64, I4 = 32 * 256, I5 = 128 * 64, NIT = I0 + I1 + I2 + I3 + I4 + I5;
        bf16* BtIn = (bf16*)(ws + WS_BTIN); bf16* BtOut = (bf16*)(ws + WS_BTOUT); bf16* BtO = (bf16*)(ws + WS_BTO); bf16* BtUp = (bf16*)(ws + WS_BTUP); bf16* BtDn = (bf16*)(ws + WS_BTDN);
        for (int it = gw; it < NIT; it += NGW) {
            int r = it;
            if (r < I0) { const int kb = r / 770, nb = r % 770, n0 = nb * 32; const int nd = n0 < 20480 ? n0 : (n0 < 20544 ? n0 - 20480 + 24576 : n0 - 64);
                transpose_item(a.in(I_WIN), N_IN, BtIn, 2048, kb * 64, n0, nd, scr, lane); continue; } r -= I0;
            if (r < I1) { transpose_item(a.in(I_WOHG), 2048, BtOut, 6144, (r / 64) * 64, (r % 64) * 32, (r % 64) * 32, scr, lane); continue; } r -= I1;
            if (r < I2) { transpose_item(a.in(I_WOGD), 2048, BtOut + 2048, 6144, (r / 64) * 64, (r % 64) * 32, (r % 64) * 32, scr, lane); continue; } r -= I2;
            if (r < I3) { transpose_item(a.in(I_WO), 2048, BtO, 2048, (r / 64) * 64, (r % 64) * 32, (r % 64) * 32, scr, lane); continue; } r -= I3;
            if (r < I4) { transpose_item(a.in(I_WUP), 8192, BtUp, 2048, (r / 256) * 64, (r % 256) * 32, (r % 256) * 32, scr, lane); continue; } r -= I4;
            transpose_item(a.in(I_WDN), 2048, BtDn, 8192, (r / 64) * 64, (r % 64) * 32, (r % 64) * 32, scr, lane);
        }
        { u32x4* z = (u32x4*)(BtIn + (size_t)N_IN * 2048); const int nz = (N_INP - N_IN) * 2048 * 2 / 16;
          for (int i = vcu * NTHREADS + tid; i < nz; i += G * NTHREADS) z[i] = (u32x4){0u, 0u, 0u, 0u}; }
    }
    SEAM(0);
    if (IN(1)) for (int rep_ = 0; rep_ < NREP(1); ++rep_) { if (rep_) { const PA ab = PA::get(); xcd_barrier((unsigned*)ab.ws() + CW_BAR, xcc, bst, wid * 64 + lane_id_(), (unsigned)G); }
        const PA a = PA::get(); unsigned char* ws = a.ws(); const int lane = lane_id_(), tid = wid * 64 + lane; (void)tid;
        const float* mod = (const float*)(ws + WS_MOD); const float* ng = a.in(I_NG); bf16* A1 = (bf16*)(ws + WS_A1);
        for (int row = gw; row < MROWS; row += NGW) {
            const f32x4* xr = (const f32x4*)xrow_ptr(a, row) + lane; const float* md = mod + (size_t)seq_of_row(row) * NADA;
            f32x4 v[8]; float ss = 0.f;
#pragma unroll
            for (int j = 0; j < 8; ++j) { v[j] = xr[64 * j]; ss += (v[j][0] * v[j][0] + v[j][1] * v[j][1]) + (v[j][2] * v[j][2] + v[j][3] * v[j][3]); }
            const float r = rsqrtf(wave_sum(ss) * (1.f / DM) + EPS);
            u32x2* o = (u32x2*)(A1 + (size_t)row * DM) + lane;
#pragma unroll
            for (int j = 0; j < 8; ++j) { const int c = 4 * lane + 256 * j; const f32x4 g = *(const f32x4*)(ng + c), sh = *(const f32x4*)(md + c), sc = *(const f32x4*)(md + 2048 + c);
                f32x4 y; _Pragma("unroll") for (int e = 0; e < 4; ++e) y[e] = v[j][e] * r * g[e] * (1.f + sc[e]) + sh[e];
                o[64 * j] = (u32x2){pk2(y[0], y[1]), pk2(y[2], y[3])}; }
        }
    }
    SEAM(1);
    if (IN(2)) for (int rep_ = 0; rep_ < NREP(2); ++rep_) { if (rep_) { const PA ab = PA::get(); xcd_barrier((unsigned*)ab.ws() + CW_BAR, xcc, bst, wid * 64 + lane_id_(), (unsigned)G); }
        const PA a = PA::get(); unsigned char* ws = a.ws(); const int lane = lane_id_(), tid = wid * 64 + lane; (void)tid;
        pg8::Gemm g{(const bf16*)(ws + WS_A1), (const bf16*)(ws + WS_BTIN), 2048, 2048, 2048}; pg8::StaticOrder S; S.init(MROWS, N_INP, G, bx, 2048);
        EpiIn E{ws, a.in(I_LB), a.in(I_ALOG), a.in(I_DTB)};
        pg8::gemm_phase<EpiIn, pg8::StaticOrder, true, true>(lds, g, S, E, wid);
    }
    SEAM(2);
    if (IN(3)) for (int rep_ = 0; rep_ < NREP(3); ++rep_) { if (rep_) { const PA ab = PA::get(); xcd_barrier((unsigned*)ab.ws() + CW_BAR, xcc, bst, wid * 64 + lane_id_(), (unsigned)G); }
        const PA a = PA::get(); unsigned char* ws = a.ws(); const int lane = lane_id_(), tid = wid * 64 + lane; (void)tid;
#ifndef NO_GP
        for (int rr_ = 0; rr_ < NREP(16); ++rr_) for (int u = bx; u < 2048; u += G) gdn_prep_unit(a, lds, u, tid, wid, lane);
#endif
#ifndef NO_HP
        for (int rr_ = 0; rr_ < NREP(17); ++rr_) for (int u = bx; u < 2048; u += G) hgrn_prep_unit(a, lds, u, tid, wid, lane);
#endif
        { const bf16* US = (const bf16*)(ws + WS_US); bf16* UCS = (bf16*)(ws + WS_UCS); const float* cw = a.in(I_CW); const float* cc = a.in(I_CC);
          for (int it = gw; it < 512 * 16; it += NGW) {
            const int row = it >> 4, g = it & 15, c = g * 512 + 8 * lane, t = row & 3, b = row >> 2;
            float x[8];
#pragma unroll
            for (int e = 0; e < 8; ++e) x[e] = 0.f;
#pragma unroll
            for (int j = 0; j < 4; ++j) {
                const int tt = t - 3 + j; float u[8];
                if (tt >= 0) { const u32x4 w = *(const u32x4*)(US + (size_t)(row - 3 + j) * CONVCH + c);
                    u[0] = bflo(w.x); u[1] = bfhi(w.x); u[2] = bflo(w.y); u[3] = bfhi(w.y); u[4] = bflo(w.z); u[5] = bfhi(w.z); u[6] = bflo(w.w); u[7] = bfhi(w.w); }
                else { const f32x4* cp = (const f32x4*)(cc + ((size_t)b * 3 + (3 + tt)) * CONVCH + c); const f32x4 w0 = cp[0], w1 = cp[1];
                    u[0] = w0[0]; u[1] = w0[1]; u[2] = w0[2]; u[3] = w0[3]; u[4] = w1[0]; u[5] = w1[1]; u[6] = w1[2]; u[7] = w1[3]; }
                const f32x4* wp = (const f32x4*)(cw + (size_t)j * CONVCH + c); const f32x4 c0 = wp[0], c1 = wp[1];
                x[0] = fmaf(c0[0], u[0], x[0]); x[1] = fmaf(c0[1], u[1], x[1]); x[2] = fmaf(c0[2], u[2], x[2]); x[3] = fmaf(c0[3], u[3], x[3]);
                x[4] = fmaf(c1[0], u[4], x[4]); x[5] = fmaf(c1[1], u[5], x[5]); x[6] = fmaf(c1[2], u[6], x[6]); x[7] = fmaf(c1[3], u[7], x[7]);
            }
            float ss = 0.f;
#pragma unroll
            for (int e = 0; e < 8; ++e) { x[e] = siluf_(x[e]); ss = fmaf(x[e], x[e], ss); }
            if (g < 8) { ss += __shfl_xor(ss, 1); ss += __shfl_xor(ss, 2); ss += __shfl_xor(ss, 4); ss += __shfl_xor(ss, 8);
                float r = rsqrtf(ss + EPS); if (g < 4) r *= 0.08838834764831845f;
#pragma unroll
                for (int e = 0; e < 8; ++e) x[e] *= r; }
            *(u32x4*)(UCS + (size_t)row * CONVCH + c) = (u32x4){pk2(x[0], x[1]), pk2(x[2], x[3]), pk2(x[4], x[5]), pk2(x[6], x[7])};
          }
          const bf16* UPr = (const bf16*)(ws + WS_UP);
          for (int i = vcu * NTHREADS + tid; i < (12 + 384) * (CONVCH / 8); i += G * NTHREADS) {
            const int rr = i / (CONVCH / 8), c = (i % (CONVCH / 8)) * 8; const bf16* src; float* dst;
            if (rr < 12) { const int b = rr / 3, j = rr % 3; src = UPr + (size_t)(b * SEQ + SEQ - 3 + j) * CONVCH + c; dst = a.out() + O_CCP + (size_t)rr * CONVCH + c; }
            else { const int r2 = rr - 12, b = r2 / 3, j = r2 % 3; src = US + (size_t)(b * DSEQ + 1 + j) * CONVCH + c; dst = a.out() + O_CCS + (size_t)r2 * CONVCH + c; }
            const u32x4 w = *(const u32x4*)src;
            ((f32x4*)dst)[0] = (f32x4){bflo(w.x), bfhi(w.x), bflo(w.y), bfhi(w.y)}; ((f32x4*)dst)[1] = (f32x4){bflo(w.z), bfhi(w.z), bflo(w.w), bfhi(w.w)};
          } }
    }
    SEAM(3);
    if (IN(4)) for (int rep_ = 0; rep_ < NREP(4); ++rep_) { if (rep_) { const PA ab = PA::get(); xcd_barrier((unsigned*)ab.ws() + CW_BAR, xcc, bst, wid * 64 + lane_id_(), (unsigned)G); }
        const PA a = PA::get(); unsigned char* ws = a.ws(); const int lane = lane_id_(), tid = wid * 64 + lane; (void)tid;
        for (int rr_ = 0; rr_ < NREP(19); ++rr_) {
#ifndef NO_GS
        if (bx < 128) gdn_seq_block(a, lds, bx, tid, wid, lane);
#endif
#ifndef NO_HS
        if (bx >= 128 && bx < 192) hgrn_seq_block(a, lds, bx - 128, tid, wid, lane);
#endif
        }
        LAS float* wl = (LAS float*)(lds + wid * 4096);
        unsigned* ctr = (unsigned*)ws + CW_WORK + rep_;
        constexpr int NI_HS = 8192, NI_GS = 16384;
#define SAMPLE_LOAD(itv, SS) do { const int ln_ = lane_id_(); const bool gd_ = (itv) < NI_GS; const int r_ = gd_ ? (itv) : (itv) - NI_GS; \
            const float* s0_ = (gd_ ? a.in(I_SGD) : a.in(I_SHG)) + (size_t)(((r_ >> 2) * 128 + 64 * (ln_ >> 5)) * 128 + 32 * (r_ & 3) + (ln_ & 31)); \
            _Pragma("unroll") for (int j = 0; j < 64; ++j) SS[j] = s0_[j * 128]; } while (0)
#define SAMPLE_RUN(itv, SS) do { const int ln = lane_id_(); if ((itv) < NI_GS) gdn_item(a, wl, (itv) >> 7, ((itv) >> 2) & 31, (itv) & 3, ln, SS); \
            else { const int r = (itv) - NI_GS; hgrn_item(a, wl, r >> 6, (r >> 2) & 15, r & 3, ln, SS); } } while (0)
        {
            volatile LAS int* tk = (volatile LAS int*)(lds + LDS_ST_OFF + 16);
            for (int ri_ = 0; ri_ < NREP(24); ++ri_)
            for (;;) {
                __syncthreads();
                if (wid == 0 && lane_id_() == 0) tk[0] = (int)atomicAdd(ctr + 2 * ri_, 16u);
                __syncthreads();
                const int base = __builtin_amdgcn_readfirstlane(tk[0]);
                if (base >= NI_HS + NI_GS) break;
                const int i0 = base + 2 * wid, i1 = i0 + 1;
                float Sa[64], Sb[64];
                SAMPLE_LOAD(i0, Sa); SAMPLE_LOAD(i1, Sb);
                SAMPLE_RUN(i0, Sa);
                SAMPLE_RUN(i1, Sb);
            }
        }
#undef SAMPLE_RUN
#undef SAMPLE_LOAD
    }
    SEAM(4);
    if (IN(5)) for (int rep_ = 0; rep_ < NREP(5); ++rep_) { if (rep_) { const PA ab = PA::get(); xcd_barrier((unsigned*)ab.ws() + CW_BAR, xcc, bst, wid * 64 + lane_id_(), (unsigned)G); }
        const PA a = PA::get(); unsigned char* ws = a.ws(); const int lane = lane_id_(), tid = wid * 64 + lane; (void)tid;
        const bf16* O16 = (const bf16*)(ws + WS_O16); bf16* OA = (bf16*)(ws + WS_OA); const bf16* Gh = (const bf16*)(ws + WS_GH); const bf16* Gz = (const bf16*)(ws + WS_GZ);
        for (int row = gw; row < MROWS; row += NGW) {
            const u32x4* op = (const u32x4*)(O16 + (size_t)row * 6144) + lane; u32x4* dp = (u32x4*)(OA + (size_t)row * 6144) + lane;
            const u32x4* ghp = (const u32x4*)(Gh + (size_t)row * 2048) + lane; const u32x4* gzp = (const u32x4*)(Gz + (size_t)row * 4096) + lane;
#pragma unroll
            for (int kg = 0; kg < 3; ++kg) {
                u32x4 ov[4], gv[4];
#pragma unroll
                for (int k4 = 0; k4 < 4; ++k4) { const int k = 4 * kg + k4; ov[k4] = op[64 * k]; gv[k4] = kg == 0 ? ghp[64 * k] : gzp[64 * (k - 4)]; }
                const f32x4* np = (const f32x4*)((kg == 0 ? a.in(I_HGN) : a.in(I_GDN)) + 8 * (lane & 15)); const f32x4 n0 = np[0], n1 = np[1];
#pragma unroll
                for (int k4 = 0; k4 < 4; ++k4) {
                    const int k = 4 * kg + k4;
                    float o[8] = {bflo(ov[k4].x), bfhi(ov[k4].x), bflo(ov[k4].y), bfhi(ov[k4].y), bflo(ov[k4].z), bfhi(ov[k4].z), bflo(ov[k4].w), bfhi(ov[k4].w)};
                    const float g[8] = {bflo(gv[k4].x), bfhi(gv[k4].x), bflo(gv[k4].y), bfhi(gv[k4].y), bflo(gv[k4].z), bfhi(gv[k4].z), bflo(gv[k4].w), bfhi(gv[k4].w)};
                    float ss = 0.f;
#pragma unroll
                    for (int e = 0; e < 8; ++e) ss = fmaf(o[e], o[e], ss);
                    ss += __shfl_xor(ss, 1); ss += __shfl_xor(ss, 2); ss += __shfl_xor(ss, 4); ss += __shfl_xor(ss, 8);
                    const float r = rsqrtf(ss * (1.f / 128.f) + EPS);
                    dp[64 * k] = (u32x4){pk2(o[0] * r * n0[0] * g[0], o[1] * r * n0[1] * g[1]), pk2(o[2] * r * n0[2] * g[2], o[3] * r * n0[3] * g[3]),
                                         pk2(o[4] * r * n1[0] * g[4], o[5] * r * n1[1] * g[5]), pk2(o[6] * r * n1[2] * g[6], o[7] * r * n1[3] * g[7])};
                }
                asm volatile("" ::: "memory");
            }
        }
    }
    SEAM(5);
    if (IN(6)) for (int rep_ = 0; rep_ < NREP(6); ++rep_) { if (rep_) { const PA ab = PA::get(); xcd_barrier((unsigned*)ab.ws() + CW_BAR, xcc, bst, wid * 64 + lane_id_(), (unsigned)G); }
        const PA a = PA::get(); unsigned char* ws = a.ws();
        pg8::Gemm g{(const bf16*)(ws + WS_OA), (const bf16*)(ws + WS_BTOUT), 6144, 6144, 6144}; TailOrder S; S.init(G, bx, 2, 0, 32, 2048, 64);
        EpiOutC E{(float*)(ws + WS_T1), (const bf16*)(ws + WS_SA), (const bf16*)(ws + WS_SB), (bf16*)(ws + WS_MG), (float*)(ws + WS_SLO)};
        pg8::gemm_phase<EpiOutC, TailOrder, true, true>(lds, g, S, E, wid);
    }
    SEAM(6);
    if (IN(7)) for (int rep_ = 0; rep_ < NREP(7); ++rep_) { if (rep_) { const PA ab = PA::get(); xcd_barrier((unsigned*)ab.ws() + CW_BAR, xcc, bst, wid * 64 + lane_id_(), (unsigned)G); }
        const PA a = PA::get(); unsigned char* ws = a.ws(); const int lane = lane_id_(), tid = wid * 64 + lane;
        const float* SL = (const float*)(ws + WS_SLO); bf16* MG = (bf16*)(ws + WS_MG) + (size_t)NPROMPT * 2048;
        for (int i = vcu * NTHREADS + tid; i < 512 * 2048 / 8; i += G * NTHREADS) {
            f32x4 s0 = {0.f, 0.f, 0.f, 0.f}, s1 = {0.f, 0.f, 0.f, 0.f};
#pragma unroll 8
            for (int k = 0; k < 32; ++k) { const f32x4* p = (const f32x4*)(SL + (size_t)k * 512 * 2048 + (size_t)i * 8); s0 += p[0]; s1 += p[1]; }
            *(u32x4*)(MG + (size_t)i * 8) = (u32x4){pk2(s0[0], s0[1]), pk2(s0[2], s0[3]), pk2(s1[0], s1[1]), pk2(s1[2], s1[3])};
        }
    }
    SEAM(7);
    if (IN(8)) for (int rep_ = 0; rep_ < NREP(8); ++rep_) { if (rep_) { const PA ab = PA::get(); xcd_barrier((unsigned*)ab.ws() + CW_BAR, xcc, bst, wid * 64 + lane_id_(), (unsigned)G); }
        const PA a = PA::get(); unsigned char* ws = a.ws();
        pg8::Gemm g{(const bf16*)(ws + WS_MG), (const bf16*)(ws + WS_BTO), 2048, 2048, 2048}; TailOrder S; S.init(G, bx, 1, 0, 32, 0, 0);
        EpiF32S E{(float*)(ws + WS_MIX), (float*)(ws + WS_SLW)};
        pg8::gemm_phase<EpiF32S, TailOrder, true, true>(lds, g, S, E, wid);
    }
    SEAM(8);
    if (IN(9)) for (int rep_ = 0; rep_ < NREP(9); ++rep_) { if (rep_) { const PA ab = PA::get(); xcd_barrier((unsigned*)ab.ws() + CW_BAR, xcc, bst, wid * 64 + lane_id_(), (unsigned)G); }
        const PA a = PA::get(); unsigned char* ws = a.ws(); const int lane = lane_id_(), tid = wid * 64 + lane; (void)tid;
        const float* mod = (const float*)(ws + WS_MOD); const float* ng = a.in(I_NG); bf16* A1 = (bf16*)(ws + WS_A1); const float* MIX = (const float*)(ws + WS_MIX); float* H = (float*)(ws + WS_H);
        for (int row = gw; row < MROWS; row += NGW) {
            const f32x4* xr = (const f32x4*)xrow_ptr(a, row) + lane; const f32x4* mr = (const f32x4*)(MIX + (size_t)row * DM) + lane; const float* md = mod + (size_t)seq_of_row(row) * NADA;
            f32x4 v[8]; float ss = 0.f;
#pragma unroll
            for (int j = 0; j < 8; ++j) {
                if (row < NPROMPT) v[j] = mr[64 * j];
                else { const f32x4* sp = (const f32x4*)(ws + WS_SLW) + (size_t)(row - NPROMPT) * 512 + lane + 64 * j; f32x4 t = sp[0];
#pragma unroll
                    for (int k = 1; k < 16; ++k) t += sp[(size_t)k * 512 * 512]; v[j] = t; }
                ss += (v[j][0] * v[j][0] + v[j][1] * v[j][1]) + (v[j][2] * v[j][2] + v[j][3] * v[j][3]); }
            const float r1 = rsqrtf(wave_sum(ss) * (1.f / DM) + EPS);
            f32x4* ho = (f32x4*)(H + (size_t)row * DM) + lane; float s2 = 0.f;
#pragma unroll
            for (int j = 0; j < 8; ++j) { const int c = 4 * lane + 256 * j; const f32x4 g = *(const f32x4*)(ng + 2048 + c), g1 = *(const f32x4*)(md + 4096 + c), x = xr[64 * j];
                _Pragma("unroll") for (int e = 0; e < 4; ++e) { v[j][e] = x[e] + g1[e] * (v[j][e] * r1 * g[e]); s2 += v[j][e] * v[j][e]; }
                ho[64 * j] = v[j]; }
            const float r2 = rsqrtf(wave_sum(s2) * (1.f / DM) + EPS);
            u32x2* o = (u32x2*)(A1 + (size_t)row * DM) + lane;
#pragma unroll
            for (int j = 0; j < 8; ++j) { const int c = 4 * lane + 256 * j; const f32x4 g = *(const f32x4*)(ng + 4096 + c), sh = *(const f32x4*)(md + 6144 + c), sc = *(const f32x4*)(md + 8192 + c);
                f32x4 y; _Pragma("unroll") for (int e = 0; e < 4; ++e) y[e] = v[j][e] * r2 * g[e] * (1.f + sc[e]) + sh[e];
                o[64 * j] = (u32x2){pk2(y[0], y[1]), pk2(y[2], y[3])}; }
        }
    }
    SEAM(9);
    if (IN(10)) for (int rep_ = 0; rep_ < NREP(10); ++rep_) { if (rep_) { const PA ab = PA::get(); xcd_barrier((unsigned*)ab.ws() + CW_BAR, xcc, bst, wid * 64 + lane_id_(), (unsigned)G); }
        const PA a = PA::get(); unsigned char* ws = a.ws(); const int lane = lane_id_(), tid = wid * 64 + lane; (void)tid;
        pg8::Gemm g{(const bf16*)(ws + WS_A1), (const bf16*)(ws + WS_BTUP), 2048, 2048, 2048}; pg8::StaticOrder S; S.init(MROWS, DFF, G, bx, 2048);
        EpiRelu2 E{(bf16*)(ws + WS_U2), DFF};
        pg8::gemm_phase<EpiRelu2, pg8::StaticOrder, true, true>(lds, g, S, E, wid);
    }
    SEAM(10);
    if (IN(11)) for (int rep_ = 0; rep_ < NREP(11); ++rep_) { if (rep_) { const PA ab = PA::get(); xcd_barrier((unsigned*)ab.ws() + CW_BAR, xcc, bst, wid * 64 + lane_id_(), (unsigned)G); }
        const PA a = PA::get(); unsigned char* ws = a.ws(); const int lane = lane_id_(), tid = wid * 64 + lane; (void)tid;
        pg8::Gemm g{(const bf16*)(ws + WS_U2), (const bf16*)(ws + WS_BTDN), DFF, DFF, DFF}; TailOrder S; S.init(G, bx, 1, 0, 128, 0, 0);
        EpiF32S E{(float*)(ws + WS_FF), (float*)(ws + WS_SLD)};
        pg8::gemm_phase<EpiF32S, TailOrder, true, true>(lds, g, S, E, wid);
    }
    SEAM(11);
    if (IN(12)) for (int rep_ = 0; rep_ < NREP(12); ++rep_) { if (rep_) { const PA ab = PA::get(); xcd_barrier((unsigned*)ab.ws() + CW_BAR, xcc, bst, wid * 64 + lane_id_(), (unsigned)G); }
        const PA a = PA::get(); unsigned char* ws = a.ws(); const int lane = lane_id_(), tid = wid * 64 + lane; (void)tid;
        const float* mod = (const float*)(ws + WS_MOD); const float* ng = a.in(I_NG); const float* FF = (const float*)(ws + WS_FF); const float* H = (const float*)(ws + WS_H);
        for (int row = gw; row < MROWS; row += NGW) {
            const f32x4* fr_ = (const f32x4*)(FF + (size_t)row * DM) + lane; const f32x4* hr = (const f32x4*)(H + (size_t)row * DM) + lane; const float* md = mod + (size_t)seq_of_row(row) * NADA;
            f32x4 v[8]; float ss = 0.f;
#pragma unroll
            for (int j = 0; j < 8; ++j) {
                if (row < NPROMPT) v[j] = fr_[64 * j];
                else { const f32x4* sp = (const f32x4*)(ws + WS_SLD) + (size_t)(row - NPROMPT) * 512 + lane + 64 * j; f32x4 t = sp[0];
#pragma unroll
                    for (int k = 1; k < 16; ++k) t += sp[(size_t)k * 512 * 512]; v[j] = t; }
                ss += (v[j][0] * v[j][0] + v[j][1] * v[j][1]) + (v[j][2] * v[j][2] + v[j][3] * v[j][3]); }
            const float r = rsqrtf(wave_sum(ss) * (1.f / DM) + EPS);
            f32x4* yo = (f32x4*)(a.out() + O_Y + (size_t)row * DM) + lane;
#pragma unroll
            for (int j = 0; j < 8; ++j) { const int c = 4 * lane + 256 * j; const f32x4 g = *(const f32x4*)(ng + 6144 + c), g2 = *(const f32x4*)(md + 10240 + c), h = hr[64 * j];
                f32x4 y; _Pragma("unroll") for (int e = 0; e < 4; ++e) y[e] = h[e] + g2[e] * (v[j][e] * r * g[e]);
                yo[64 * j] = y; }
        }
    }
#undef IN
#undef SEAM
}

constexpr int N_PHASES = 13;
extern "C" void kernel_launch(void* const* d_in, const int* in_sizes, int n_in, void* d_out, int out_size, void* d_ws, size_t ws_size, hipStream_t stream) {
    static int grid = 0;
    if (grid == 0) {
        if (n_in != 22 || (size_t)out_size != O_END || ws_size < WS_END) { fprintf(stderr, "kernel_launch: unexpected shapes: n_in %d out %d ws %zu\n", n_in, out_size, ws_size); grid = -1; return; }
        int dev = 0, cus = 0, per_cu = 0;
        if (hipGetDevice(&dev) != hipSuccess || hipDeviceGetAttribute(&cus, hipDeviceAttributeMultiprocessorCount, dev) != hipSuccess) { grid = -1; return; }
        if (hipFuncSetAttribute((const void*)fwd, hipFuncAttributeMaxDynamicSharedMemorySize, LDS_BYTES) != hipSuccess) { fprintf(stderr, "kernel_launch: hipFuncSetAttribute failed\n"); grid = -1; return; }
        if (hipOccupancyMaxActiveBlocksPerMultiprocessor(&per_cu, (const void*)fwd, NTHREADS, LDS_BYTES) != hipSuccess || per_cu < 1) { fprintf(stderr, "kernel_launch: occupancy query says %d\n", per_cu); (void)hipGetLastError(); per_cu = 1; }
        grid = cus;
    }
    if (grid < 0) return;
    if (hipMemsetAsync(d_ws, 0, CTL_ZERO_BYTES, stream) != hipSuccess) { fprintf(stderr, "kernel_launch: memset failed\n"); return; }
    Args a{};
    for (int i = 0; i < 22; ++i) a.in[i] = (const float*)d_in[i];
    a.out = (float*)d_out; a.ws = (unsigned char*)d_ws;
#ifdef MULTI_LAUNCH
    for (int p = 0; p < N_PHASES; ++p) { a.ph_lo = p; a.ph_hi = p + 1; hipLaunchKernelGGL(fwd, dim3(grid), dim3(NTHREADS), LDS_BYTES, stream, a); }
#else
    a.ph_lo = 0; a.ph_hi = N_PHASES;
    void* args[] = {&a};
    hipError_t e = hipLaunchCooperativeKernel((const void*)fwd, dim3(grid), dim3(NTHREADS), args, LDS_BYTES, stream);
    if (e != hipSuccess) fprintf(stderr, "cooperative launch failed: %s (grid %d)\n", hipGetErrorString(e), grid);
#endif
}
```

Before: 2.667 ms.

## Prefetch recurrence chunks, restage adaLN weights in LDS, and per-wave sample work queues

Several unrelated changes land together. The adaLN modulation GEMM now stages the weight tile into LDS as bf16 with 48-column blocks instead of doing strided per-lane global loads. The sample-path recurrence switches from a block-wide atomic ticket to per-wave tickets over 32 group counters, and hoists each item's inputs ahead of its compute. The chunked GDN/HGRN sequence kernels double-buffer the next chunk record through registers in the upper waves, which adds two barriers per chunk. The GDN solve hoists its right-hand-side build out of the repeat loop, the phase-0 grid sync becomes an xcd barrier, and new REP_MASK repeat hooks are added.

```diff
diff --git a/kernel.hip b/kernel.hip
--- a/kernel.hip
+++ b/kernel.hip
@@ -4,6 +4,10 @@
 #include <cstdint>
 namespace cg = cooperative_groups;
 __device__ __forceinline__ int lane_id_() { int l; asm volatile("v_mbcnt_lo_u32_b32 %0, -1, 0\n\tv_mbcnt_hi_u32_b32 %0, -1, %0" : "=v"(l)); return l; }
+#ifndef REP_MASK
+#define REP_MASK 0
+#endif
+#define NREP(k) (1 + ((REP_MASK >> (k)) & 1))
 namespace pg8 {
 #define PG8_LAS __attribute__((address_space(3)))
 typedef unsigned short bf16_t;
@@ -124,7 +128,7 @@
             }
         }
         if constexpr (ALIGN_EPI) { if (wr == 0) PG8_BAR; }
-        if constexpr (!Epi::AFTER_DRAIN) { E(acc, cur, wr, wc, fr, fq); S.done(cur); }
+        if constexpr (!Epi::AFTER_DRAIN) { for (int re_ = 0; re_ < NREP(27); ++re_) E(acc, cur, wr, wc, fr, fq); S.done(cur); }
         if (!has_next) break;
 #pragma unroll
         for (int a = 0; a < 2; ++a)
@@ -163,10 +167,6 @@
 typedef unsigned u32x4 __attribute__((ext_vector_type(4)));
 typedef unsigned u32x2 __attribute__((ext_vector_type(2)));
 
-#ifndef REP_MASK
-#define REP_MASK 0
-#endif
-#define NREP(k) (1 + ((REP_MASK >> (k)) & 1))
 constexpr int NWAVES = 8, NTHREADS = 512;
 constexpr int DM = 2048, MROWS = 8704, NPROMPT = 8192, NSEQ = 132, SEQ = 2048, DSEQ = 4;
 constexpr int N_IN = 24640, N_INP = 24832, CONVCH = 8192, DFF = 8192, NADA = 12288;
@@ -435,41 +435,53 @@
 }
 __device__ __forceinline__ void mod_item(const PA& a, LAS unsigned char* lds, int cb, int tid, int wid, int lane) {
     constexpr int AST = 264;
-    LAS bf16* As = (LAS bf16*)lds;
+    LAS bf16* As = (LAS bf16*)lds; LAS bf16* Wt = (LAS bf16*)(lds + 144 * AST * 2);
     const float* cp = a.in(I_CP); const float* cs = a.in(I_CS); const float* W = a.in(I_WADA); const float* bada = a.in(I_BADA);
     float* mod = (float*)(a.ws() + WS_MOD);
-    const int nt = wid & 3, mh = wid >> 2, fr = lane & 15, fq = lane >> 4, n = cb * 64 + nt * 16 + fr;
+    const int nt = wid % 3, mh = wid / 3, fr = lane & 15, fq = lane >> 4, n0 = cb * 48;
     f32x4 acc[5];
 #pragma unroll
     for (int i = 0; i < 5; ++i) acc[i] = (f32x4){0.f, 0.f, 0.f, 0.f};
     for (int kc = 0; kc < 8; ++kc) {
         __syncthreads();
-        for (int e = tid; e < 144 * 64; e += NTHREADS) {
-            const int s = e >> 6, q = e & 63; u32x2 w = {0u, 0u};
-            if (s < NSEQ) { const float* src = (s < 4 ? cp + (size_t)s * 2048 : cs + (size_t)(s - 4) * 2048) + kc * 256 + q * 4; const f32x4 x = *(const f32x4*)src;
-                w.x = pk2(siluf_(x[0]), siluf_(x[1])); w.y = pk2(siluf_(x[2]), siluf_(x[3])); }
-            *(LAS u32x2*)(As + s * AST + q * 4) = w;
+        {
+            f32x4 xv[18];
+#pragma unroll
+            for (int i = 0; i < 18; ++i) { const int e = tid + i * NTHREADS, s = e >> 6, q = e & 63;
+                if (s < NSEQ) xv[i] = *(const f32x4*)((s < 4 ? cp + (size_t)s * 2048 : cs + (size_t)(s - 4) * 2048) + kc * 256 + q * 4); else xv[i] = (f32x4){0.f, 0.f, 0.f, 0.f}; }
+#pragma unroll
+            for (int i = 0; i < 18; ++i) { const int e = tid + i * NTHREADS, s = e >> 6, q = e & 63;
+                *(LAS u32x2*)(As + s * AST + q * 4) = (u32x2){pk2(siluf_(xv[i][0]), siluf_(xv[i][1])), pk2(siluf_(xv[i][2]), siluf_(xv[i][3]))}; }
+        }
+#pragma unroll
+        for (int i = 0; i < 6; ++i) {
+            const int e = tid + i * NTHREADS, k = e / 12, c4 = e % 12;
+            const f32x4 x = *(const f32x4*)(W + (size_t)(kc * 256 + k) * NADA + n0 + 4 * c4);
+            *(LAS u32x2*)(Wt + k * 52 + 4 * c4) = (u32x2){pk2(x[0], x[1]), pk2(x[2], x[3])};
         }
         __syncthreads();
+        if (wid < 6) {
 #pragma unroll 2
-        for (int ks = 0; ks < 8; ++ks) {
-            const int k0 = kc * 256 + ks * 32 + 8 * fq;
-            bf16x8 b;
-#pragma unroll
-            for (int j = 0; j < 8; ++j) b[j] = (short)f2bf(W[(size_t)(k0 + j) * NADA + n]);
-#pragma unroll
-            for (int i = 0; i < 5; ++i) {
-                const int mt = mh * 5 + i;
-                if (mt < 9) { const bf16x8 av = *(const LAS bf16x8*)(As + (mt * 16 + fr) * AST + ks * 32 + 8 * fq);
-                    acc[i] = __builtin_amdgcn_mfma_f32_16x16x32_bf16(av, b, acc[i], 0, 0, 0); }
-            }
-        }
-    }
-    const float bb = bada[n];
-#pragma unroll
-    for (int i = 0; i < 5; ++i)
-#pragma unroll
-        for (int r = 0; r < 4; ++r) { const int s = (mh * 5 + i) * 16 + 4 * fq + r; if (s < NSEQ) mod[(size_t)s * NADA + n] = acc[i][r] + bb; }
+            for (int ks = 0; ks < 8; ++ks) {
+                const LAS bf16* bp = Wt + (ks * 32 + 8 * fq) * 52 + nt * 16 + fr;
+                const u32x4 bw = {(unsigned)bp[0] | ((unsigned)bp[52] << 16), (unsigned)bp[104] | ((unsigned)bp[156] << 16), (unsigned)bp[208] | ((unsigned)bp[260] << 16), (unsigned)bp[312] | ((unsigned)bp[364] << 16)};
+                const bf16x8 b = __builtin_bit_cast(bf16x8, bw);
+#pragma unroll
+                for (int i = 0; i < 5; ++i) {
+                    const int mt = mh * 5 + i;
+                    if (mt < 9) { const bf16x8 av = *(const LAS bf16x8*)(As + (mt * 16 + fr) * AST + ks * 32 + 8 * fq);
+                        acc[i] = __builtin_amdgcn_mfma_f32_16x16x32_bf16(av, b, acc[i], 0, 0, 0); }
+                }
+            }
+        }
+    }
+    if (wid < 6) {
+        const int n = n0 + nt * 16 + fr; const float bb = bada[n];
+#pragma unroll
+        for (int i = 0; i < 5; ++i)
+#pragma unroll
+            for (int r = 0; r < 4; ++r) { const int s = (mh * 5 + i) * 16 + 4 * fq + r; if (s < NSEQ) mod[(size_t)s * NADA + n] = acc[i][r] + bb; }
+    }
 }
 
 __device__ __forceinline__ const float* xrow_ptr(const PA& a, int row) { return row < NPROMPT ? a.in(I_XP) + (size_t)row * DM : a.in(I_XS) + (size_t)(row - NPROMPT) * DM; }
@@ -477,17 +489,36 @@
 
 __device__ __forceinline__ float ldg_agent(const float* p) { return __hip_atomic_load(p, __ATOMIC_RELAXED, __HIP_MEMORY_SCOPE_AGENT); }
 __device__ __forceinline__ float xhalf_sum(float v) { return v + __shfl_xor(v, 32); }
-__device__ __forceinline__ void hgrn_item(const PA& a, LAS float* wl, int b, int h, int quarter, int lane, float (&S)[64]) {
-    const bf16* Qh = (const bf16*)(a.ws() + WS_QHS); const float* F = (const float*)(a.ws() + WS_FS); const bf16* Ih = (const bf16*)(a.ws() + WS_IS);
+constexpr int NI_GS = 16384, NI_HS = 8192;
+__device__ __forceinline__ void item_inputs(const PA& a, int it, int lane, float (&tin)[4][7]) {
+    if (it < NI_GS) {
+        const bf16* UC = (const bf16*)(a.ws() + WS_UCS); const float* BL = (const float*)(a.ws() + WS_BL);
+        const int b = it >> 7, vh = (it >> 2) & 31, dv = (it & 3) * 32 + (lane & 31), qh = vh >> 1;
+#pragma unroll
+        for (int t = 0; t < DSEQ; ++t) {
+            const unsigned ro = (unsigned)(b * DSEQ + t) * 8192u + qh * 128, rb = (unsigned)(NPROMPT + b * DSEQ + t) * 64u + vh;
+            tin[t][0] = bf2f(UC[ro + lane]); tin[t][1] = bf2f(UC[ro + 64 + lane]); tin[t][2] = bf2f(UC[ro + 2048 + lane]); tin[t][3] = bf2f(UC[ro + 2048 + 64 + lane]);
+            tin[t][4] = bf2f(UC[(unsigned)(b * DSEQ + t) * 8192u + 4096 + vh * 128 + dv]); tin[t][5] = ldg_agent(BL + rb); tin[t][6] = ldg_agent(BL + rb + 32);
+        }
+    } else {
+        const bf16* Qh = (const bf16*)(a.ws() + WS_QHS); const float* F = (const float*)(a.ws() + WS_FS); const bf16* Ih = (const bf16*)(a.ws() + WS_IS);
+        const int r = it - NI_GS, b = r >> 6, h = (r >> 2) & 15, dv = (r & 3) * 32 + (lane & 31);
+#pragma unroll
+        for (int t = 0; t < DSEQ; ++t) {
+            const unsigned ro = (unsigned)(b * DSEQ + t) * 2048u + h * 128;
+            tin[t][0] = bf2f(Qh[ro + lane]); tin[t][1] = bf2f(Qh[ro + 64 + lane]); tin[t][2] = F[ro + lane]; tin[t][3] = F[ro + 64 + lane]; tin[t][4] = bf2f(Ih[ro + dv]); tin[t][5] = 0.f; tin[t][6] = 0.f;
+        }
+    }
+}
+__device__ __forceinline__ void hgrn_item(const PA& a, LAS float* wl, int b, int h, int quarter, int lane, const float (&tin)[4][7], float (&S)[64]) {
     bf16* O16 = (bf16*)(a.ws() + WS_O16);
     const int c = lane & 31, hh = lane >> 5, dv = quarter * 32 + c;
     const unsigned sidx = (unsigned)((b * 16 + h) * 128 + 64 * hh) * 128u + dv;
     LAS float* qs = wl; LAS float* fs = wl + 128;
-#pragma unroll 1
+#pragma unroll
     for (int t = 0; t < DSEQ; ++t) {
-        const unsigned ro = (unsigned)(b * DSEQ + t) * 2048u + h * 128;
-        const float q0 = bf2f(Qh[ro + lane]), q1 = bf2f(Qh[ro + 64 + lane]), f0 = F[ro + lane], f1 = F[ro + 64 + lane], iv = bf2f(Ih[ro + dv]);
-        qs[lane] = q0; qs[64 + lane] = q1; fs[lane] = f0; fs[64 + lane] = f1;
+        const float iv = tin[t][4];
+        qs[lane] = tin[t][0]; qs[64 + lane] = tin[t][1]; fs[lane] = tin[t][2]; fs[64 + lane] = tin[t][3];
         float o0 = 0.f, o1 = 0.f, o2 = 0.f, o3 = 0.f;
 #pragma unroll
         for (int j4 = 0; j4 < 16; ++j4) {
@@ -499,22 +530,20 @@
         }
         const float o = xhalf_sum((o0 + o1) + (o2 + o3));
         if (hh == 0) O16[(unsigned)(NPROMPT + b * DSEQ + t) * 6144u + h * 128 + dv] = (bf16)(pk2(o, 0.f) & 0xffffu);
+        asm volatile("" ::: "memory");
     }
     float* so = a.out() + O_HGS + sidx;
 #pragma unroll
     for (int j = 0; j < 64; ++j) so[j * 128] = S[j];
 }
-__device__ __forceinline__ void gdn_item(const PA& a, LAS float* wl, int b, int vh, int quarter, int lane, float (&S)[64]) {
-    const bf16* UC = (const bf16*)(a.ws() + WS_UCS); const float* BL = (const float*)(a.ws() + WS_BL);
+__device__ __forceinline__ void gdn_item(const PA& a, LAS float* wl, int b, int vh, int quarter, int lane, const float (&tin)[4][7], float (&S)[64]) {
     bf16* O16 = (bf16*)(a.ws() + WS_O16);
-    const int c = lane & 31, hh = lane >> 5, dv = quarter * 32 + c, qh = vh >> 1;
+    const int c = lane & 31, hh = lane >> 5, dv = quarter * 32 + c;
     const unsigned sidx = (unsigned)((b * 32 + vh) * 128 + 64 * hh) * 128u + dv;
     LAS float* qs = wl; LAS float* ks = wl + 128;
-#pragma unroll 1
+#pragma unroll
     for (int t = 0; t < DSEQ; ++t) {
-        const unsigned ro = (unsigned)(b * DSEQ + t) * 8192u + qh * 128, rv = (unsigned)(b * DSEQ + t) * 8192u + 4096 + vh * 128, rb = (unsigned)(NPROMPT + b * DSEQ + t) * 64u + vh;
-        const float q0 = bf2f(UC[ro + lane]), q1 = bf2f(UC[ro + 64 + lane]), k0 = bf2f(UC[ro + 2048 + lane]), k1 = bf2f(UC[ro + 2048 + 64 + lane]), vv = bf2f(UC[rv + dv]);
-        const float beta = ldg_agent(BL + rb), al = __expf(ldg_agent(BL + rb + 32));
+        const float q0 = tin[t][0], q1 = tin[t][1], k0 = tin[t][2], k1 = tin[t][3], vv = tin[t][4], beta = tin[t][5], al = __expf(tin[t][6]);
         qs[lane] = q0; qs[64 + lane] = q1; ks[lane] = k0; ks[64 + lane] = k1;
         const float qk = wave_sum_sw(q0 * k0 + q1 * k1);
         float c0 = 0.f, c1 = 0.f, c2 = 0.f, c3 = 0.f, o0 = 0.f, o1 = 0.f, o2 = 0.f, o3 = 0.f;
@@ -533,6 +562,7 @@
             S[4 * j4 + 2] = fmaf(k4[2], dlt, al * S[4 * j4 + 2]); S[4 * j4 + 3] = fmaf(k4[3], dlt, al * S[4 * j4 + 3]);
         }
         if (hh == 0) O16[(unsigned)(NPROMPT + b * DSEQ + t) * 6144u + 2048 + vh * 128 + dv] = (bf16)(pk2(fmaf(al, qS, qk * dlt), 0.f) & 0xffffu);
+        asm volatile("" ::: "memory");
     }
     float* so = a.out() + O_GDS + sidx;
 #pragma unroll
@@ -672,16 +702,19 @@
 #pragma unroll
         for (int n = 0; n < 16; ++n) { const int idx = e + 256 * n, t = idx >> 6, s = idx & 63; ATT[(vhh * 64 + t) * GP_TST + s] = (bf16)(cvtpk(att[n], 0.f) & 0xffffu); }
     }
-    float X[64];
+    float X[64], R0[64];
+    {
+        const int vhh = tid >> 8, cc = tid & 255;
+        const LAS float* bet = BG + vhh * 64; const LAS float* eg = BG + 384 + vhh * 64;
+        const LAS bf16* src = (cc < 128) ? (VS + vhh * (64 * GP_ST) + cc) : (KS + (cc - 128));
+        const bool isw = cc >= 128;
+#pragma unroll
+        for (int t = 0; t < 64; ++t) { const float bt = bet[t] * (isw ? eg[t] : 1.f); R0[t] = bf2f(src[t * GP_ST]) * bt; }
+    }
     for (int r3_ = 0; r3_ < NREP(21); ++r3_) {
         const int vhh = tid >> 8, cc = tid & 255;
-        {
-            const LAS float* bet = BG + vhh * 64; const LAS float* eg = BG + 384 + vhh * 64;
-            const LAS bf16* src = (cc < 128) ? (VS + vhh * (64 * GP_ST) + cc) : (KS + (cc - 128));
-            const bool isw = cc >= 128;
-#pragma unroll
-            for (int t = 0; t < 64; ++t) { const float bt = bet[t] * (isw ? eg[t] : 1.f); X[t] = bf2f(src[t * GP_ST]) * bt; }
-        }
+#pragma unroll
+        for (int t = 0; t < 64; ++t) X[t] = R0[t];
         __syncthreads();
 #define GDN_SOLVE_QUARTER(QQ, S4LO) \
         _Pragma("unroll 1") for (int tb = 4 * (QQ); tb < 4 * (QQ) + 4; ++tb) { \
@@ -864,23 +897,36 @@
     for (int d = 0; d < 4; ++d)
 #pragma unroll
         for (int i = 0; i < 16; ++i) S[d][i] = 0.f;
+    const unsigned char* rec0 = ws + WS_GREC + (size_t)((b * 32 + vh) * 32) * GREC_BYTES;
+    stage_image<7>(lds, rec0, GR_IMG, tid);
+    u32x4 un[2][2]; float decn = 0.f;
+    if (wid < 4) { decn = ldg_agent((const float*)(rec0 + GR_DEC));
+#pragma unroll
+        for (int rt = 0; rt < 2; ++rt) { const u32x4* up = (const u32x4*)(rec0 + GR_U + ((slab * 2 + rt) * 64 + lane) * 32); un[rt][0] = up[0]; un[rt][1] = up[1]; } }
     for (int c = 0; c < 32; ++c) {
-        const unsigned char* rec = ws + WS_GREC + (size_t)((b * 32 + vh) * 32 + c) * GREC_BYTES;
-        stage_image<7>(lds, rec, GR_IMG, tid);
+        const unsigned char* recn = rec0 + (size_t)(c + 1 < 32 ? c + 1 : c) * GREC_BYTES;
+        u32x4 vimg[14];
+        if (wid >= 4) {
+            unsigned off0 = (unsigned)(tid - 256) * 16u; asm volatile("" : "+v"(off0));
+#pragma unroll
+            for (int i = 0; i < 14; ++i) vimg[i] = *(const u32x4*)(recn + i * 4096 + off0);
+        }
         asm volatile("" : "+v"(lane));
         const int r = lane & 31, h = lane >> 5;
         if (wid < 4) {
-            const float dec = ldg_agent((const float*)(rec + GR_DEC));
+            const float dec = decn;
             f32x16 P1[2], P2[2];
 #pragma unroll
             for (int rt = 0; rt < 2; ++rt) {
-                const u32x4* up = (const u32x4*)(rec + GR_U + ((slab * 2 + rt) * 64 + lane) * 32);
-                const u32x4 u0 = up[0], u1 = up[1];
+                const u32x4 u0 = un[rt][0], u1 = un[rt][1];
                 P1[rt][0] = bflo(u0.x); P1[rt][1] = bfhi(u0.x); P1[rt][2] = bflo(u0.y); P1[rt][3] = bfhi(u0.y); P1[rt][4] = bflo(u0.z); P1[rt][5] = bfhi(u0.z); P1[rt][6] = bflo(u0.w); P1[rt][7] = bfhi(u0.w);
                 P1[rt][8] = bflo(u1.x); P1[rt][9] = bfhi(u1.x); P1[rt][10] = bflo(u1.y); P1[rt][11] = bfhi(u1.y); P1[rt][12] = bflo(u1.z); P1[rt][13] = bfhi(u1.z); P1[rt][14] = bflo(u1.w); P1[rt][15] = bfhi(u1.w);
 #pragma unroll
                 for (int i = 0; i < 16; ++i) P2[rt][i] = 0.f;
             }
+            decn = ldg_agent((const float*)(recn + GR_DEC));
+#pragma unroll
+            for (int rt = 0; rt < 2; ++rt) { const u32x4* up = (const u32x4*)(recn + GR_U + ((slab * 2 + rt) * 64 + lane) * 32); un[rt][0] = up[0]; un[rt][1] = up[1]; }
 #pragma unroll
             for (int d = 0; d < 4; ++d) {
                 const bf16x8 b0 = pack_acc<0>(S[d]), b1 = pack_acc<1>(S[d]);
@@ -914,6 +960,11 @@
                 __builtin_amdgcn_sched_barrier(0);
             }
         }
+        __syncthreads();
+        if (wid >= 4 && c + 1 < 32) { unsigned off0 = (unsigned)(tid - 256) * 16u; asm volatile("" : "+v"(off0));
+#pragma unroll
+            for (int i = 0; i < 14; ++i) *(LAS u32x4*)(lds + i * 4096 + off0) = vimg[i]; }
+        __syncthreads();
     }
     if (wid < 4) {
         asm volatile("" : "+v"(lane)); const int r = lane & 31, h = lane >> 5;
@@ -935,8 +986,16 @@
     for (int d = 0; d < 4; ++d)
 #pragma unroll
         for (int i = 0; i < 16; ++i) S[d][i] = 0.f;
+    const unsigned char* rec0 = ws + WS_HREC + (size_t)((b * 16 + hd) * 32) * HREC_BYTES;
+    stage_image<8>(lds, rec0, HR_IMG, tid);
     for (int c = 0; c < 32; ++c) {
-        stage_image<8>(lds, ws + WS_HREC + (size_t)((b * 16 + hd) * 32 + c) * HREC_BYTES, HR_IMG, tid);
+        const unsigned char* recn = rec0 + (size_t)(c + 1 < 32 ? c + 1 : c) * HREC_BYTES;
+        u32x4 vimg[15];
+        if (wid >= 4) {
+            unsigned off0 = (unsigned)(tid - 256) * 16u; asm volatile("" : "+v"(off0));
+#pragma unroll
+            for (int i = 0; i < 15; ++i) if (i < 14 || off0 + 14 * 4096 < (unsigned)HR_IMG) vimg[i] = *(const u32x4*)(recn + i * 4096 + off0);
+        }
         asm volatile("" : "+v"(lane));
         const int r = lane & 31, h = lane >> 5;
         if (wid < 4) {
@@ -978,6 +1037,11 @@
                 __builtin_amdgcn_sched_barrier(0);
             }
         }
+        __syncthreads();
+        if (wid >= 4 && c + 1 < 32) { unsigned off0 = (unsigned)(tid - 256) * 16u; asm volatile("" : "+v"(off0));
+#pragma unroll
+            for (int i = 0; i < 15; ++i) if (i < 14 || off0 + 14 * 4096 < (unsigned)HR_IMG) *(LAS u32x4*)(lds + i * 4096 + off0) = vimg[i]; }
+        __syncthreads();
     }
     if (wid < 4) {
         asm volatile("" : "+v"(lane)); const int r = lane & 31, h = lane >> 5;
@@ -1042,6 +1106,7 @@
     }
     __syncthreads();
 }
+constexpr int CW_CNT = 8192;
 constexpr int CW_WORK = 64;
 constexpr int CW_BAR = 4096;
 constexpr size_t CTL_ZERO_BYTES = 65536;
@@ -1054,6 +1119,7 @@
     const int G = gridDim.x, bx = blockIdx.x;
     const int vcu = (G % 8 == 0) ? (bx % 8) * (G / 8) + bx / 8 : bx;
     const int gw = vcu * NWAVES + wid, NGW = G * NWAVES;
+    if (PA::get().ph_lo() == -12345) cg::this_grid().sync();
     volatile LAS unsigned* bst = (volatile LAS unsigned*)(lds + LDS_ST_OFF);
     const unsigned xcc = xb_xcc_id();
     { const PA a0 = PA::get(); const int l0 = lane_id_(); if (wid == 0 && l0 < 2) bst[l0] = 0u;
@@ -1063,17 +1129,16 @@
 #define PH_MASK 0xffff
 #endif
 #define IN(k) (((PH_MASK >> (k)) & 1) && ph_in(k))
-#define SEAM(k) do { if (IN(k) && IN((k) + 1)) { if ((k) == 0) cg::this_grid().sync(); \
-    else { const PA ab = PA::get(); xcd_barrier((unsigned*)ab.ws() + CW_BAR, xcc, bst, wid * 64 + lane_id_(), (unsigned)G); } } } while (0)
+#define SEAM(k) do { if (IN(k) && IN((k) + 1)) { const PA ab = PA::get(); xcd_barrier((unsigned*)ab.ws() + CW_BAR, xcc, bst, wid * 64 + lane_id_(), (unsigned)G); } } while (0)
 
     if (IN(0)) for (int rep_ = 0; rep_ < NREP(0); ++rep_) { if (rep_) { const PA ab = PA::get(); xcd_barrier((unsigned*)ab.ws() + CW_BAR, xcc, bst, wid * 64 + lane_id_(), (unsigned)G); }
         const PA a = PA::get(); unsigned char* ws = a.ws(); const int lane = lane_id_(), tid = wid * 64 + lane; (void)tid;
-        for (int cb = vcu; cb < NADA / 64; cb += G) mod_item(a, lds, cb, tid, wid, lane);
+        for (int rm_ = 0; rm_ < NREP(25); ++rm_) for (int cb = vcu; cb < NADA / 48; cb += G) mod_item(a, lds, cb, tid, wid, lane);
         __syncthreads();
         LAS float* scr = (LAS float*)(lds + wid * 16384);
         constexpr int I0 = 32 * 770, I1 = 32 * 64, I2 = 64 * 64, I3 = 32 * 64, I4 = 32 * 256, I5 = 128 * 64, NIT = I0 + I1 + I2 + I3 + I4 + I5;
         bf16* BtIn = (bf16*)(ws + WS_BTIN); bf16* BtOut = (bf16*)(ws + WS_BTOUT); bf16* BtO = (bf16*)(ws + WS_BTO); bf16* BtUp = (bf16*)(ws + WS_BTUP); bf16* BtDn = (bf16*)(ws + WS_BTDN);
-        for (int it = gw; it < NIT; it += NGW) {
+        for (int rt_ = 0; rt_ < NREP(26); ++rt_) for (int it = gw; it < NIT; it += NGW) {
             int r = it;
             if (r < I0) { const int kb = r / 770, nb = r % 770, n0 = nb * 32; const int nd = n0 < 20480 ? n0 : (n0 < 20544 ? n0 - 20480 + 24576 : n0 - 64);
                 transpose_item(a.in(I_WIN), N_IN, BtIn, 2048, kb * 64, n0, nd, scr, lane); continue; } r -= I0;
@@ -1165,32 +1230,31 @@
         if (bx >= 128 && bx < 192) hgrn_seq_block(a, lds, bx - 128, tid, wid, lane);
 #endif
         }
-        LAS float* wl = (LAS float*)(lds + wid * 4096);
-        unsigned* ctr = (unsigned*)ws + CW_WORK + rep_;
-        constexpr int NI_HS = 8192, NI_GS = 16384;
+        __syncthreads();
+        {
+            LAS float* wl = (LAS float*)(lds + wid * 4096);
+            const int grp = bx & 31;
+            unsigned* ctr = (unsigned*)ws + CW_CNT + grp * 64 + rep_ * 2048;
+#define SAMPLE_TICKET(pv) do { unsigned t_ = 0; if (lane_id_() == 0) t_ = atomicAdd(ctr, 1u); pv = (int)__builtin_amdgcn_readfirstlane(t_); } while (0)
 #define SAMPLE_LOAD(itv, SS) do { const int ln_ = lane_id_(); const bool gd_ = (itv) < NI_GS; const int r_ = gd_ ? (itv) : (itv) - NI_GS; \
             const float* s0_ = (gd_ ? a.in(I_SGD) : a.in(I_SHG)) + (size_t)(((r_ >> 2) * 128 + 64 * (ln_ >> 5)) * 128 + 32 * (r_ & 3) + (ln_ & 31)); \
             _Pragma("unroll") for (int j = 0; j < 64; ++j) SS[j] = s0_[j * 128]; } while (0)
-#define SAMPLE_RUN(itv, SS) do { const int ln = lane_id_(); if ((itv) < NI_GS) gdn_item(a, wl, (itv) >> 7, ((itv) >> 2) & 31, (itv) & 3, ln, SS); \
-            else { const int r = (itv) - NI_GS; hgrn_item(a, wl, r >> 6, (r >> 2) & 15, r & 3, ln, SS); } } while (0)
-        {
-            volatile LAS int* tk = (volatile LAS int*)(lds + LDS_ST_OFF + 16);
-            for (int ri_ = 0; ri_ < NREP(24); ++ri_)
-            for (;;) {
-                __syncthreads();
-                if (wid == 0 && lane_id_() == 0) tk[0] = (int)atomicAdd(ctr + 2 * ri_, 16u);
-                __syncthreads();
-                const int base = __builtin_amdgcn_readfirstlane(tk[0]);
-                if (base >= NI_HS + NI_GS) break;
-                const int i0 = base + 2 * wid, i1 = i0 + 1;
-                float Sa[64], Sb[64];
-                SAMPLE_LOAD(i0, Sa); SAMPLE_LOAD(i1, Sb);
-                SAMPLE_RUN(i0, Sa);
-                SAMPLE_RUN(i1, Sb);
-            }
-        }
+#define SAMPLE_RUN(itv, TT, SS) do { const int ln = lane_id_(); if ((itv) < NI_GS) gdn_item(a, wl, (itv) >> 7, ((itv) >> 2) & 31, (itv) & 3, ln, TT, SS); \
+            else { const int r = (itv) - NI_GS; hgrn_item(a, wl, r >> 6, (r >> 2) & 15, r & 3, ln, TT, SS); } } while (0)
+            int itk; SAMPLE_TICKET(itk);
+            while (itk < 768) {
+                const int i0 = grp * 768 + itk;
+                float ta[4][7], Sa[64];
+                item_inputs(a, i0, lane_id_(), ta);
+                SAMPLE_LOAD(i0, Sa);
+                int inext; SAMPLE_TICKET(inext);
+                SAMPLE_RUN(i0, ta, Sa);
+                itk = inext;
+            }
 #undef SAMPLE_RUN
 #undef SAMPLE_LOAD
+#undef SAMPLE_TICKET
+        }
     }
     SEAM(4);
     if (IN(5)) for (int rep_ = 0; rep_ < NREP(5); ++rep_) { if (rep_) { const PA ab = PA::get(); xcd_barrier((unsigned*)ab.ws() + CW_BAR, xcc, bst, wid * 64 + lane_id_(), (unsigned)G); }
```

Result: faster. 2.599 ms (-2.5%).
